# Kernel optimization log

Measured on AMD Instinct MI355X. Metric: run time of the kernel, lower is better.

## Reference

```python
"""Hybrid bidirectional encoder trunk (DEPTH layers) applied to two request groups with the same weights.

Inputs:
  x_prompt (BATCH, SEQ, D_MODEL), x_sample (DEC_BATCH, DEC_SEQ, D_MODEL)
  p_prompt (DEPTH, BATCH, SEQ, PLE_DIM), p_sample (DEPTH, DEC_BATCH, DEC_SEQ, PLE_DIM)
  weights stacked over a leading DEPTH axis.
Outputs: (y_prompt (BATCH, SEQ, D_MODEL), y_sample (DEC_BATCH, DEC_SEQ, D_MODEL)).

Each layer: pre-RMSNorm -> one combined input projection whose columns are split into three
parallel head groups (A: dilated sliding-window softmax attention, B: bidirectional GLA,
C: bidirectional multi-scale retention) -> concat -> one output projection -> residual;
pre-RMSNorm squared-ReLU MLP -> residual; gated per-layer input embedding -> residual.
"""
import jax, jax.numpy as jnp
from jax import lax

D_MODEL = 1024
BATCH = 2
SEQ = 16384
DEPTH = 2
DEC_BATCH = 32
DEC_SEQ = 2048

HEAD_DIM = 64
A_HEADS = 8
A_WIDTH = A_HEADS * HEAD_DIM
A_PATTERNS = ((128, 1), (512, 4), (2048, 16))
ROPE_THETA = 500000.0
ROPE_DIM = HEAD_DIM // 4
B_HEADS = 4
B_KDIM = 32
B_VDIM = 64
B_QK = B_HEADS * B_KDIM
B_WIDTH = B_HEADS * B_VDIM
B_GATE_RANK = 16
B_GATE_TAU = 16.0
B_CHUNK = 64
C_HEADS = 4
C_DIM = 64
C_WIDTH = C_HEADS * C_DIM
C_CHUNK = 128
RET_THETA = 10000.0
IN_SPLITS = (A_WIDTH, A_WIDTH, A_WIDTH,
             B_QK, B_QK, B_WIDTH, B_WIDTH, 2 * B_GATE_RANK,
             C_WIDTH, C_WIDTH, C_WIDTH, C_WIDTH)
N_IN = 3 * A_WIDTH + 2 * B_QK + 2 * B_WIDTH + 2 * B_GATE_RANK + 4 * C_WIDTH
MIX_WIDTH = A_WIDTH + B_WIDTH + C_WIDTH
D_FF = 4 * D_MODEL
PLE_DIM = 256
EPS = 1e-6
NEG = -1e30


def rmsnorm(x, g):
    xf = x.astype(jnp.float32)
    y = xf * lax.rsqrt(jnp.mean(xf * xf, axis=-1, keepdims=True) + EPS)
    return (y * g.astype(jnp.float32)).astype(x.dtype)


def head_rmsnorm(x, g):
    b, s, h, d = x.shape
    return rmsnorm(x, g.reshape(h, d)).reshape(b, s, h * d)


def rotary(x, pos, rot_dim, theta):
    half = rot_dim // 2
    inv_freq = 1.0 / (theta ** (jnp.arange(half, dtype=jnp.float32) * (2.0 / rot_dim)))
    ang = pos[:, None] * inv_freq[None, :]
    cos = jnp.cos(ang)[None, :, None, :]
    sin = jnp.sin(ang)[None, :, None, :]
    x1 = x[..., :half]
    x2 = x[..., half:rot_dim]
    return jnp.concatenate([x1 * cos - x2 * sin, x2 * cos + x1 * sin, x[..., rot_dim:]], axis=-1)


def banded_attention(q, k, v, radius):
    n, L, h, d = q.shape
    w = radius
    nb = -(-L // w)
    lp = nb * w
    qb = jnp.pad(q, ((0, 0), (0, lp - L), (0, 0), (0, 0))).reshape(n, nb, w, h, d)

    def windows(t):
        tb = jnp.pad(t, ((0, 0), (w, lp - L + w), (0, 0), (0, 0))).reshape(n, nb + 2, w, h, d)
        return jnp.concatenate([tb[:, :-2], tb[:, 1:-1], tb[:, 2:]], axis=2)

    kw = windows(k)
    vw = windows(v)
    qpos = jnp.arange(nb)[:, None] * w + jnp.arange(w)[None, :]
    kpos = jnp.arange(nb)[:, None] * w - w + jnp.arange(3 * w)[None, :]
    rel = qpos[:, :, None] - kpos[:, None, :]
    mask = (jnp.abs(rel) <= radius) & (kpos[:, None, :] >= 0) & (kpos[:, None, :] < L)
    s = jnp.einsum('nbqhd,nbkhd->nbhqk', qb, kw)
    s = jnp.where(mask[None, :, None], s, NEG)
    m = jnp.max(s, axis=-1, keepdims=True)
    p = jnp.exp(s - m)
    den = jnp.sum(p, axis=-1, keepdims=True)
    o = jnp.einsum('nbhqk,nbkhd->nbqhd', p, vw) / jnp.swapaxes(den, 2, 3)
    lse = jnp.swapaxes((m + jnp.log(den))[..., 0], 2, 3)
    return o.reshape(n, lp, h, d)[:, :L], lse.reshape(n, lp, h)[:, :L]


def dilated_attention(q, k, v):
    b, s, h, d = q.shape
    outs = []
    lses = []
    for window, dil in A_PATTERNS:
        radius = window // (2 * dil)
        n_sub = s // dil

        def to_res(t):
            return t.reshape(b, n_sub, dil, h, d).transpose(0, 2, 1, 3, 4).reshape(b * dil, n_sub, h, d)

        o, lse = banded_attention(to_res(q), to_res(k), to_res(v), radius)
        outs.append(o.reshape(b, dil, n_sub, h, d).transpose(0, 2, 1, 3, 4).reshape(b, s, h, d))
        lses.append(lse.reshape(b, dil, n_sub, h).transpose(0, 2, 1, 3).reshape(b, s, h))
    wts = jax.nn.softmax(jnp.stack(lses), axis=0)
    return jnp.einsum('gbsh,gbshd->bshd', wts, jnp.stack(outs))


def gla_chunked(q, k, v, log_a, strict):
    bn, s, h, kd = q.shape
    vd = v.shape[-1]
    c = B_CHUNK
    nc = s // c

    def chunks(t):
        return t.reshape(bn, nc, c, h, t.shape[-1]).transpose(1, 0, 3, 2, 4)

    qc, kc, vc = chunks(q), chunks(k), chunks(v)
    bc = jnp.cumsum(chunks(log_a), axis=3)
    idx = jnp.arange(c)
    mask = (idx[None, :] < idx[:, None]) if strict else (idx[None, :] <= idx[:, None])

    def step(state, inp):
        qt, kt, vt, bt = inp
        inter = jnp.einsum('bhtk,bhkv->bhtv', qt * jnp.exp(bt), state)
        diff = bt[:, :, :, None, :] - bt[:, :, None, :, :]
        decay = jnp.exp(jnp.where(mask[:, :, None], diff, NEG))
        att = jnp.einsum('bhtk,bhsk,bhtsk->bhts', qt, kt, decay)
        intra = jnp.einsum('bhts,bhsv->bhtv', att, vt)
        blast = bt[:, :, -1:, :]
        new_state = jnp.exp(blast[:, :, 0, :])[..., None] * state + jnp.einsum(
            'bhsk,bhsv->bhkv', kt * jnp.exp(blast - bt), vt)
        return new_state, inter + intra

    _, o = lax.scan(step, jnp.zeros((bn, h, kd, vd), jnp.float32), (qc, kc, vc, bc))
    return o.transpose(1, 0, 3, 2, 4).reshape(bn, s, h, vd)


def retention_chunked(q, k, v, log_gamma, strict):
    bn, s, h, d = q.shape
    c = C_CHUNK
    nc = s // c
    qc = q.reshape(bn, nc, c, h, d)
    kc = k.reshape(bn, nc, c, h, d)
    vc = v.reshape(bn, nc, c, h, d)
    idx = jnp.arange(c, dtype=jnp.float32)
    rel = idx[:, None] - idx[None, :]
    mask = (rel > 0) if strict else (rel >= 0)
    dmat = jnp.where(mask[None], jnp.exp(jnp.where(mask, rel, 0.0)[None] * log_gamma[:, None, None]), 0.0)
    scores = jnp.einsum('bnthd,bnshd->bnhts', qc, kc) * dmat[None, None]
    intra = jnp.einsum('bnhts,bnshe->bnthe', scores, vc)
    kdec = jnp.exp((c - 1.0 - idx)[None, :] * log_gamma[:, None])
    chunk_kv = jnp.einsum('bnshd,bnshe,hs->nbhde', kc, vc, kdec)
    chunk_decay = jnp.exp(c * log_gamma)[None, :, None, None]

    def step(r, kv):
        return chunk_decay * r + kv, r

    _, r_prev = lax.scan(step, jnp.zeros((bn, h, d, d), jnp.float32), chunk_kv)
    qdec = jnp.exp((idx + 1.0)[None, :] * log_gamma[:, None])
    inter = jnp.einsum('bnthd,nbhde,ht->bnthe', qc, r_prev, qdec)
    return (intra + inter).reshape(bn, s, h, d)


def rev(t):
    return t[:, ::-1]


def trunk_layer(h, ple, ln_mix, w_in, attn_q_norm, attn_k_norm, gla_gate_up, gla_gate_bias,
                gla_out_norm, ret_decay_raw, ret_out_norm, w_out, ln_mlp, w_mlp_in, w_mlp_out,
                ln_pe, w_pe_gate, w_pe_proj):
    bn, s, _ = h.shape
    dt = h.dtype
    f32 = jnp.float32
    u = rmsnorm(h, ln_mix)
    z = (u @ w_in).astype(f32)
    points = []
    acc = 0
    for width in IN_SPLITS[:-1]:
        acc += width
        points.append(acc)
    aq, ak, av, bq, bk, bv, br, bg, cq, ck, cv, cg = jnp.split(z, points, axis=-1)
    pos = jnp.arange(s, dtype=f32)

    aq = rotary(rmsnorm(aq.reshape(bn, s, A_HEADS, HEAD_DIM), attn_q_norm), pos, ROPE_DIM, ROPE_THETA) * (HEAD_DIM ** -0.5)
    ak = rotary(rmsnorm(ak.reshape(bn, s, A_HEADS, HEAD_DIM), attn_k_norm), pos, ROPE_DIM, ROPE_THETA)
    av = av.reshape(bn, s, A_HEADS, HEAD_DIM)
    o_a = dilated_attention(aq, ak, av).reshape(bn, s, A_WIDTH)

    bq = bq.reshape(bn, s, B_HEADS, B_KDIM) * (B_KDIM ** -0.5)
    bk = bk.reshape(bn, s, B_HEADS, B_KDIM)
    bv = bv.reshape(bn, s, B_HEADS, B_VDIM)
    glr = bg.reshape(bn, s, 2, B_GATE_RANK)
    gate_logits = jnp.einsum('bsjr,jrk->jbsk', glr, gla_gate_up.astype(f32)) + gla_gate_bias.astype(f32)[:, None, None, :]
    log_a = (jax.nn.log_sigmoid(gate_logits) / B_GATE_TAU).reshape(2, bn, s, B_HEADS, B_KDIM)
    o_bf = gla_chunked(bq, bk, bv, log_a[0], False)
    o_bb = rev(gla_chunked(rev(bq), rev(bk), rev(bv), rev(log_a[1]), True))
    o_b = head_rmsnorm(o_bf + o_bb, gla_out_norm) * jax.nn.silu(br)

    cq = rotary(cq.reshape(bn, s, C_HEADS, C_DIM), pos, C_DIM, RET_THETA)
    ck = rotary(ck.reshape(bn, s, C_HEADS, C_DIM), pos, C_DIM, RET_THETA) * (C_DIM ** -0.5)
    cv = cv.reshape(bn, s, C_HEADS, C_DIM)
    log_gamma = jax.nn.log_sigmoid(ret_decay_raw.astype(f32))
    o_cf = retention_chunked(cq, ck, cv, log_gamma[0], False)
    o_cb = rev(retention_chunked(rev(cq), rev(ck), rev(cv), log_gamma[1], True))
    o_c = head_rmsnorm(o_cf + o_cb, ret_out_norm) * jax.nn.silu(cg)

    mix = jnp.concatenate([o_a, o_b, o_c], axis=-1).astype(dt)
    h = h + mix @ w_out

    m = rmsnorm(h, ln_mlp)
    h = h + jnp.square(jax.nn.relu(m @ w_mlp_in)) @ w_mlp_out

    gate = jax.nn.sigmoid(rmsnorm(h, ln_pe) @ w_pe_gate)
    return h + gate * (ple @ w_pe_proj)


def run_trunk(x, p, ln_mix, w_in, attn_q_norm, attn_k_norm, gla_gate_up, gla_gate_bias,
              gla_out_norm, ret_decay_raw, ret_out_norm, w_out, ln_mlp, w_mlp_in, w_mlp_out,
              ln_pe, w_pe_gate, w_pe_proj):
    h = x
    for i in range(DEPTH):
        h = trunk_layer(h, p[i], ln_mix[i], w_in[i], attn_q_norm[i], attn_k_norm[i],
                        gla_gate_up[i], gla_gate_bias[i], gla_out_norm[i], ret_decay_raw[i],
                        ret_out_norm[i], w_out[i], ln_mlp[i], w_mlp_in[i], w_mlp_out[i],
                        ln_pe[i], w_pe_gate[i], w_pe_proj[i])
    return h


def setup_inputs(seed: int = 0) -> dict:
    key = jax.random.key(seed)
    ks = jax.random.split(key, 24)
    f32 = jnp.float32

    def nrm(k, shape, scale):
        return jax.random.normal(k, shape, f32) * scale

    ret_base = jnp.log(2.0 ** (5.0 + jnp.arange(C_HEADS, dtype=f32)) - 1.0)
    return {
        'x_prompt': nrm(ks[0], (BATCH, SEQ, D_MODEL), 1.0),
        'x_sample': nrm(ks[1], (DEC_BATCH, DEC_SEQ, D_MODEL), 1.0),
        'p_prompt': nrm(ks[2], (DEPTH, BATCH, SEQ, PLE_DIM), 1.0),
        'p_sample': nrm(ks[3], (DEPTH, DEC_BATCH, DEC_SEQ, PLE_DIM), 1.0),
        'ln_mix': 1.0 + nrm(ks[4], (DEPTH, D_MODEL), 0.02),
        'w_in': nrm(ks[5], (DEPTH, D_MODEL, N_IN), D_MODEL ** -0.5),
        'attn_q_norm': 1.0 + nrm(ks[6], (DEPTH, HEAD_DIM), 0.02),
        'attn_k_norm': 1.0 + nrm(ks[7], (DEPTH, HEAD_DIM), 0.02),
        'gla_gate_up': nrm(ks[8], (DEPTH, 2, B_GATE_RANK, B_QK), B_GATE_RANK ** -0.5),
        'gla_gate_bias': nrm(ks[9], (DEPTH, 2, B_QK), 0.1),
        'gla_out_norm': 1.0 + nrm(ks[10], (DEPTH, B_WIDTH), 0.02),
        'ret_decay_raw': ret_base[None, None, :] + nrm(ks[11], (DEPTH, 2, C_HEADS), 0.1),
        'ret_out_norm': 1.0 + nrm(ks[12], (DEPTH, C_WIDTH), 0.02),
        'w_out': nrm(ks[13], (DEPTH, MIX_WIDTH, D_MODEL), MIX_WIDTH ** -0.5),
        'ln_mlp': 1.0 + nrm(ks[14], (DEPTH, D_MODEL), 0.02),
        'w_mlp_in': nrm(ks[15], (DEPTH, D_MODEL, D_FF), D_MODEL ** -0.5),
        'w_mlp_out': nrm(ks[16], (DEPTH, D_FF, D_MODEL), D_FF ** -0.5),
        'ln_pe': 1.0 + nrm(ks[17], (DEPTH, D_MODEL), 0.02),
        'w_pe_gate': nrm(ks[18], (DEPTH, D_MODEL, D_MODEL), D_MODEL ** -0.5),
        'w_pe_proj': nrm(ks[19], (DEPTH, PLE_DIM, D_MODEL), PLE_DIM ** -0.5),
    }


def reference(x_prompt, x_sample, p_prompt, p_sample, ln_mix, w_in, attn_q_norm, attn_k_norm,
              gla_gate_up, gla_gate_bias, gla_out_norm, ret_decay_raw, ret_out_norm, w_out,
              ln_mlp, w_mlp_in, w_mlp_out, ln_pe, w_pe_gate, w_pe_proj):
    y_prompt = run_trunk(x_prompt, p_prompt, ln_mix, w_in, attn_q_norm, attn_k_norm,
                         gla_gate_up, gla_gate_bias, gla_out_norm, ret_decay_raw, ret_out_norm,
                         w_out, ln_mlp, w_mlp_in, w_mlp_out, ln_pe, w_pe_gate, w_pe_proj)
    y_sample = run_trunk(x_sample, p_sample, ln_mix, w_in, attn_q_norm, attn_k_norm,
                         gla_gate_up, gla_gate_bias, gla_out_norm, ret_decay_raw, ret_out_norm,
                         w_out, ln_mlp, w_mlp_in, w_mlp_out, ln_pe, w_pe_gate, w_pe_proj)
    return (y_prompt, y_sample)
```

## Files before the change

### kernel.hip

```cpp
#include <hip/hip_runtime.h>
#include <hip/hip_cooperative_groups.h>
#include <cstdio>
#include <cstdint>
namespace cg = cooperative_groups;

typedef unsigned short bf16_t;
typedef short bf16x8 __attribute__((ext_vector_type(8)));
typedef float f32x4 __attribute__((ext_vector_type(4)));
typedef unsigned u32x4 __attribute__((ext_vector_type(4)));
typedef unsigned u32x2 __attribute__((ext_vector_type(2)));

constexpr int D = 1024, MG = 32768, NGROUPS = 3, NLAYER = 2;
constexpr int ZW = 3584, DFF = 4096, PLE = 256, NIN = 3360;
constexpr int NTHR = 512;
constexpr int NCH = MG / 64;
constexpr int NCR = MG / 128;
constexpr float EPS = 1e-6f;
constexpr int ZC_AQ = 0, ZC_AK = 512, ZC_AV = 1024, ZC_BQ = 1536, ZC_BK = 1664, ZC_BV = 1792, ZC_BR = 2048,
              ZC_GF = 2304, ZC_GB = 2432, ZC_CQ = 2560, ZC_CK = 2816, ZC_CV = 3072, ZC_CG = 3328;
constexpr size_t WO_IN = 0, WO_OUT = WO_IN + (size_t)ZW * D, WO_MI = WO_OUT + (size_t)D * D, WO_MO = WO_MI + (size_t)DFF * D,
                 WO_PG = WO_MO + (size_t)D * DFF, WO_PP = WO_PG + (size_t)D * D, W_LAYER = WO_PP + (size_t)D * PLE;
constexpr size_t WS_WT = 0;
constexpr size_t WS_TAB = WS_WT + W_LAYER * 2 * NLAYER;
constexpr size_t WS_HB = WS_TAB + (size_t)16384 * 40 * 2 * 4;
constexpr size_t WS_HB1 = WS_HB + (size_t)MG * D * 2;
constexpr size_t WS_SSQ = WS_HB1 + (size_t)MG * D * 2;
constexpr size_t WS_Z = WS_SSQ + (size_t)3 * MG * 16 * 4;
constexpr size_t WS_MIX = WS_Z + (size_t)MG * ZW * 2;
constexpr size_t WS_HID = WS_MIX + (size_t)MG * D * 2;
constexpr size_t WS_PB = WS_HID + (size_t)MG * DFF * 2;
constexpr size_t WS_PLE = WS_PB + (size_t)MG * D * 2;
constexpr size_t WS_GS = WS_PLE + (size_t)NLAYER * MG * PLE * 2;
constexpr size_t WS_GD = WS_GS + (size_t)2 * NCH * 4 * 2048 * 4;
constexpr size_t WS_RS = WS_GD + (size_t)2 * NCH * 4 * 32 * 4;
constexpr size_t WS_BAR = WS_RS + (size_t)2 * NCR * 4 * 4096 * 4;
constexpr size_t WS_END = WS_BAR + 16384;

constexpr int LDS_BYTES = 139264;

extern __shared__ __attribute__((aligned(16))) unsigned char g_lds[];

struct Params {
    const float* x_prompt; const float* x_sample; const float* p_prompt; const float* p_sample;
    const float* ln_mix; const float* w_in; const float* attn_q_norm; const float* attn_k_norm;
    const float* gla_gate_up; const float* gla_gate_bias; const float* gla_out_norm; const float* ret_decay_raw;
    const float* ret_out_norm; const float* w_out; const float* ln_mlp; const float* w_mlp_in; const float* w_mlp_out;
    const float* ln_pe; const float* w_pe_gate; const float* w_pe_proj;
    float* out; unsigned char* ws;
};

typedef float f32x2_t __attribute__((ext_vector_type(2)));
typedef __bf16 bf16x2_t __attribute__((ext_vector_type(2)));
__device__ __forceinline__ unsigned cvt_pk_bf16(float lo, float hi) { const f32x2_t v = {lo, hi}; return __builtin_bit_cast(unsigned, __builtin_convertvector(v, bf16x2_t)); }
__device__ __forceinline__ float bf2f(unsigned short b) { return __uint_as_float(((unsigned)b) << 16); }
__device__ __forceinline__ float bflo(unsigned w) { return __uint_as_float(w << 16); }
__device__ __forceinline__ float bfhi(unsigned w) { return __uint_as_float(w & 0xffff0000u); }
__device__ __forceinline__ bf16x8 pack8(const float (&v)[8]) {
    u32x4 w; w.x = cvt_pk_bf16(v[0], v[1]); w.y = cvt_pk_bf16(v[2], v[3]); w.z = cvt_pk_bf16(v[4], v[5]); w.w = cvt_pk_bf16(v[6], v[7]);
    return __builtin_bit_cast(bf16x8, w);
}
__device__ __forceinline__ void unpack8(bf16x8 b, float (&v)[8]) {
    u32x4 w = __builtin_bit_cast(u32x4, b);
    v[0] = bflo(w.x); v[1] = bfhi(w.x); v[2] = bflo(w.y); v[3] = bfhi(w.y); v[4] = bflo(w.z); v[5] = bfhi(w.z); v[6] = bflo(w.w); v[7] = bfhi(w.w);
}
__device__ __forceinline__ bf16x8 gather8(const bf16_t* base, int stride) {
    bf16x8 r;
#pragma unroll
    for (int j = 0; j < 8; ++j) r[j] = (short)base[j * stride];
    return r;
}
__device__ __forceinline__ bf16x8 ld8f_pack(const float* p) {
    f32x4 a = *(const f32x4*)p, b = *(const f32x4*)(p + 4);
    u32x4 w; w.x = cvt_pk_bf16(a.x, a.y); w.y = cvt_pk_bf16(a.z, a.w); w.z = cvt_pk_bf16(b.x, b.y); w.w = cvt_pk_bf16(b.z, b.w);
    return __builtin_bit_cast(bf16x8, w);
}
__device__ __forceinline__ int opaque_tid() { int t = threadIdx.x; asm volatile("" : "+v"(t)); return t; }
#define LDS_FENCE() asm volatile("s_waitcnt lgkmcnt(0)" ::: "memory")
#define MFMA16(a, b, c) __builtin_amdgcn_mfma_f32_16x16x32_bf16((a), (b), (c), 0, 0, 0)

constexpr int BM = 256, BK = 64, HALF = 128, HT = HALF * BK;
__device__ __forceinline__ int lds_byte(int r, int c) {
    int st = (r >> 4) * 2 + (c >> 5), rr = r & 15, cc = c & 31, ob = rr * 64 + cc * 2;
    return st * 1024 + (ob ^ (((ob >> 9) & 1) << 5));
}
__device__ __forceinline__ void stage_rc(int b, int& R, int& C) {
    int st = b / 1024, sb = b % 1024, swz = sb ^ (((sb >> 9) & 1) << 5);
    R = (st >> 1) * 16 + swz / 64; C = (st & 1) * 32 + (swz % 64) / 2;
}
__device__ __forceinline__ bool tile_of(int L, int nM, int nN, int& pm, int& pn) {
    const int nwg = nM * nN; if (L >= nwg) return false;
    int wgid = L; { const int q = nwg / 8, r = nwg % 8, xcd = wgid % 8, off = wgid / 8; wgid = (xcd < r ? xcd * (q + 1) : r * (q + 1) + (xcd - r) * q) + off; }
    const int nig = 8 * nN, gid = wgid / nig, fm = gid * 8, gsz = (nM - fm) < 8 ? (nM - fm) : 8;
    pm = fm + ((wgid % nig) % gsz); pn = (wgid % nig) / gsz; return true;
}

template <class Epi>
__device__ __forceinline__ void gemm_tile(const bf16_t* __restrict__ A, int lda, const bf16_t* __restrict__ Bt, int ldb, int K, int brow, int bcol, const Epi& epi) {
    const int tid = opaque_tid();
    bf16_t* shm = (bf16_t*)g_lds;
#define SA(b, h) (shm + ((b) * 2 + (h)) * HT)
#define SB(b, h) (shm + (4 + (b) * 2 + (h)) * HT)
#define STAGE(P, BASE, LD, br, kt) do { const int _so = ((br) * (LD) + (kt) * BK) * 2; \
    for (int _i = 0; _i < 2; ++_i) { \
      __builtin_amdgcn_raw_ptr_buffer_load_lds(((&(LD) == &lda) ? rsA : rsB), (__attribute__((address_space(3))) void*)((char*)(P) + wid * 1024 + _i * 8192), 16, \
          ((&(LD) == &lda) ? offA[_i] : offB[_i]), _so, 0, 0); } } while (0)
#define LDA(dst, b, h) for (int m = 0; m < 4; ++m) for (int k = 0; k < 2; ++k) \
    dst[m][k] = *reinterpret_cast<const bf16x8*>((char*)SA(b, h) + lds_byte(wr * 64 + m * 16 + fr, k * 32 + fq * 8))
#define LDB(dst, b, h) for (int n = 0; n < 2; ++n) for (int k = 0; k < 2; ++k) \
    dst[n][k] = *reinterpret_cast<const bf16x8*>((char*)SB(b, h) + lds_byte(wc * 32 + n * 16 + fr, k * 32 + fq * 8))
#define MMA(ai, bj, At, Bt_) do { __builtin_amdgcn_s_setprio(1); \
    for (int m = 0; m < 4; ++m) for (int n = 0; n < 2; ++n) for (int k = 0; k < 2; ++k) \
      acc[ai][bj][m][n] = __builtin_amdgcn_mfma_f32_16x16x32_bf16(At[m][k], Bt_[n][k], acc[ai][bj][m][n], 0, 0, 0); \
    __builtin_amdgcn_s_setprio(0); } while (0)
#define WAIT_V(n) asm volatile("s_waitcnt vmcnt(" #n ")" ::: "memory")
#define WAIT_L(n) asm volatile("s_waitcnt lgkmcnt(" #n ")" ::: "memory")
#define BAR __builtin_amdgcn_s_barrier()
#define SCHED __builtin_amdgcn_sched_barrier(0)
    const int wid = __builtin_amdgcn_readfirstlane(tid >> 6), lane = tid & 63, wr = wid >> 2, wc = wid & 3, fr = lane & 15, fq = lane >> 4;
    f32x4 acc[2][2][4][2] = {};
    bf16x8 At[4][2], B0[2][2], B1[2][2];
    const int nt = K / BK;
    const __amdgpu_buffer_rsrc_t rsA = __builtin_amdgcn_make_buffer_rsrc((void*)A, (short)0, 0x7ffffff0, 0x00020000);
    const __amdgpu_buffer_rsrc_t rsB = __builtin_amdgcn_make_buffer_rsrc((void*)Bt, (short)0, 0x7ffffff0, 0x00020000);
    unsigned offA[2], offB[2];
    for (int _i = 0; _i < 2; ++_i) { int _r, _c; stage_rc(tid * 16 + _i * 8192, _r, _c); offA[_i] = (unsigned)(_r * lda + _c) * 2u; offB[_i] = (unsigned)(_r * ldb + _c) * 2u; }
    STAGE(SB(0, 0), Bt, ldb, bcol, 0); STAGE(SA(0, 0), A, lda, brow, 0);
    STAGE(SB(0, 1), Bt, ldb, bcol + HALF, 0); STAGE(SA(0, 1), A, lda, brow + HALF, 0);
    if (wr == 1) BAR;
    WAIT_V(4); BAR;
    STAGE(SB(1, 0), Bt, ldb, bcol, 1); STAGE(SA(1, 0), A, lda, brow, 1); STAGE(SB(1, 1), Bt, ldb, bcol + HALF, 1);
    WAIT_V(6); BAR;
#pragma unroll 1
    for (int t = 0; t < nt - 2; t += 2) {
        LDB(B0, 0, 0); SCHED; LDA(At, 0, 0); STAGE(SA(1, 1), A, lda, brow + HALF, t + 1);
        WAIT_L(8); BAR; WAIT_L(0); MMA(0, 0, At, B0); BAR; SCHED;
        LDB(B1, 0, 1); STAGE(SB(0, 0), Bt, ldb, bcol, t + 2);
        BAR; WAIT_L(0); MMA(0, 1, At, B1); BAR;
        LDA(At, 0, 1); STAGE(SA(0, 0), A, lda, brow, t + 2);
        BAR; WAIT_L(0); MMA(1, 0, At, B0); BAR; SCHED;
        STAGE(SB(0, 1), Bt, ldb, bcol + HALF, t + 2);
        WAIT_V(6); BAR; MMA(1, 1, At, B1); BAR;
        LDB(B0, 1, 0); SCHED; LDA(At, 1, 0); STAGE(SA(0, 1), A, lda, brow + HALF, t + 2);
        WAIT_L(8); BAR; WAIT_L(0); MMA(0, 0, At, B0); BAR; SCHED;
        LDB(B1, 1, 1); STAGE(SB(1, 0), Bt, ldb, bcol, t + 3);
        BAR; WAIT_L(0); MMA(0, 1, At, B1); BAR;
        LDA(At, 1, 1); STAGE(SA(1, 0), A, lda, brow, t + 3);
        BAR; WAIT_L(0); MMA(1, 0, At, B0); BAR; SCHED;
        STAGE(SB(1, 1), Bt, ldb, bcol + HALF, t + 3);
        WAIT_V(6); BAR; MMA(1, 1, At, B1); BAR;
    }
    { LDB(B0, 0, 0); LDA(At, 0, 0); STAGE(SA(1, 1), A, lda, brow + HALF, nt - 1);
      BAR; WAIT_L(0); MMA(0, 0, At, B0); BAR;
      LDB(B1, 0, 1); BAR; WAIT_L(0); MMA(0, 1, At, B1); BAR;
      LDA(At, 0, 1); WAIT_V(4); BAR; WAIT_L(0); MMA(1, 0, At, B0); MMA(1, 1, At, B1); BAR; }
    { LDB(B0, 1, 0); LDA(At, 1, 0); WAIT_V(2); BAR; WAIT_L(0); MMA(0, 0, At, B0); BAR;
      LDB(B1, 1, 1); WAIT_V(0); BAR; WAIT_L(0); MMA(0, 1, At, B1); BAR;
      LDA(At, 1, 1); BAR; WAIT_L(0); MMA(1, 0, At, B0); MMA(1, 1, At, B1); BAR; }
    if (wr == 0) BAR;
    float* ep = (float*)g_lds;
    __syncthreads();
#pragma unroll
    for (int ai = 0; ai < 2; ++ai) {
        if (ai) __syncthreads();
#pragma unroll
        for (int bj = 0; bj < 2; ++bj)
#pragma unroll
            for (int m = 0; m < 4; ++m)
#pragma unroll
                for (int n = 0; n < 2; ++n)
#pragma unroll
                    for (int j = 0; j < 4; ++j)
                        ep[(wr * 64 + m * 16 + fq * 4 + j) * 260 + bj * HALF + wc * 32 + n * 16 + fr] = acc[ai][bj][m][n][j];
        __syncthreads();
        int lane_e = tid & 63; asm volatile("" : "+v"(lane_e));
        const int row0 = brow + ai * HALF + wid * 16;
        const float rsv = epi.begin(row0, lane_e);
#pragma unroll 4
        for (int i = 0; i < 16; ++i) {
            const f32x4 v = *(const f32x4*)(ep + (wid * 16 + i) * 260 + 4 * lane_e);
            epi.row(v, row0 + i, bcol + 4 * lane_e, lane_e, __shfl(rsv, 4 * i));
        }
    }
    __syncthreads();
#undef SA
#undef SB
#undef STAGE
#undef LDA
#undef LDB
#undef MMA
}

template <class Epi>
__device__ __forceinline__ void gemm_phase(const bf16_t* A, int lda, const bf16_t* Bt, int ldb, int M, int N, int K, const Epi& epi) {
    const int nM = M / BM, nN = N / BM;
    for (int i = 0;; ++i) {
        int pm, pn; if (!tile_of(i * (int)gridDim.x + (int)blockIdx.x, nM, nN, pm, pn)) break;
        gemm_tile(A, lda, Bt, ldb, K, pm * BM, pn * BM, epi);
    }
}

__device__ __forceinline__ float rstd16(const float* ssq, int row0, int lane) {
    const f32x4 q = *(const f32x4*)(ssq + (size_t)(row0 + (lane >> 2)) * 16 + 4 * (lane & 3));
    float s = (q.x + q.y) + (q.z + q.w); s += __shfl_xor(s, 1); s += __shfl_xor(s, 2);
    return rsqrtf(s * (1.0f / D) + EPS);
}
__device__ __forceinline__ float seg_sum16(float s) { s += __shfl_xor(s, 1); s += __shfl_xor(s, 2); s += __shfl_xor(s, 4); s += __shfl_xor(s, 8); return s; }
__device__ __forceinline__ void st4_bf16(bf16_t* d, float a, float b, float c, float e) { u32x2 w; w.x = cvt_pk_bf16(a, b); w.y = cvt_pk_bf16(c, e); *(u32x2*)d = w; }

struct EpiIn {
    bf16_t* Z; const float* ssq; const float* qn; const float* kn; const float* gbias; const float* tab; int smask;
    __device__ __forceinline__ float begin(int row0, int lane) const { return rstd16(ssq, row0, lane); }
    __device__ __forceinline__ void row(f32x4 v, int row, int col, int lane, float rstd) const {
        const int pos = row & smask, c = col & 63, sl = lane & 15;
        bf16_t* dst = Z + (size_t)row * ZW + col;
        if (col < ZC_AV) {
            const bool isq = col < ZC_AK;
            const f32x4 gn = *(const f32x4*)((isq ? qn : kn) + c);
            const float ss = seg_sum16((v.x * v.x + v.y * v.y) + (v.z * v.z + v.w * v.w));
            const float r = rsqrtf(ss * rstd * rstd * (1.0f / 64) + EPS) * rstd * (isq ? 0.125f : 1.0f);
            v.x *= r * gn.x; v.y *= r * gn.y; v.z *= r * gn.z; v.w *= r * gn.w;
            f32x4 pv; pv.x = __shfl_xor(v.x, 2); pv.y = __shfl_xor(v.y, 2); pv.z = __shfl_xor(v.z, 2); pv.w = __shfl_xor(v.w, 2);
            if (sl < 4) {
                const float* cs = tab + (size_t)pos * 80 + 2 * (c & 7);
                const f32x4 t0 = *(const f32x4*)cs, t1 = *(const f32x4*)(cs + 4);
                if (sl < 2) { v.x = v.x * t0.x - pv.x * t0.y; v.y = v.y * t0.z - pv.y * t0.w; v.z = v.z * t1.x - pv.z * t1.y; v.w = v.w * t1.z - pv.w * t1.w; }
                else        { v.x = v.x * t0.x + pv.x * t0.y; v.y = v.y * t0.z + pv.y * t0.w; v.z = v.z * t1.x + pv.z * t1.y; v.w = v.w * t1.z + pv.w * t1.w; }
            }
            st4_bf16(dst, v.x, v.y, v.z, v.w);
        } else if (col >= ZC_GF && col < ZC_CQ) {
            const f32x4 bb = *(const f32x4*)(gbias + (col - ZC_GF));
            float x[4] = {v.x * rstd + bb.x, v.y * rstd + bb.y, v.z * rstd + bb.z, v.w * rstd + bb.w}; unsigned short hb[4];
#pragma unroll
            for (int i = 0; i < 4; ++i) { const float ls = fminf(x[i], 0.f) - __logf(1.0f + __expf(-fabsf(x[i]))); const _Float16 hv = (_Float16)(ls * 0.0625f); hb[i] = __builtin_bit_cast(unsigned short, hv); }
            u32x2 w; w.x = hb[0] | ((unsigned)hb[1] << 16); w.y = hb[2] | ((unsigned)hb[3] << 16);
            *(u32x2*)dst = w;
        } else if (col >= ZC_CQ && col < ZC_CV) {
            const float sc = rstd * ((col >= ZC_CK) ? 0.125f : 1.0f);
            v.x *= sc; v.y *= sc; v.z *= sc; v.w *= sc;
            f32x4 pv; pv.x = __shfl_xor(v.x, 8); pv.y = __shfl_xor(v.y, 8); pv.z = __shfl_xor(v.z, 8); pv.w = __shfl_xor(v.w, 8);
            const float* cs = tab + (size_t)pos * 80 + 16 + 2 * (c & 31);
            const f32x4 t0 = *(const f32x4*)cs, t1 = *(const f32x4*)(cs + 4);
            if (sl < 8) { v.x = v.x * t0.x - pv.x * t0.y; v.y = v.y * t0.z - pv.y * t0.w; v.z = v.z * t1.x - pv.z * t1.y; v.w = v.w * t1.z - pv.w * t1.w; }
            else        { v.x = v.x * t0.x + pv.x * t0.y; v.y = v.y * t0.z + pv.y * t0.w; v.z = v.z * t1.x + pv.z * t1.y; v.w = v.w * t1.z + pv.w * t1.w; }
            st4_bf16(dst, v.x, v.y, v.z, v.w);
        } else {
            const float sc = rstd * ((col >= ZC_BQ && col < ZC_BK) ? 0.17677669529663687f : 1.0f);
            st4_bf16(dst, v.x * sc, v.y * sc, v.z * sc, v.w * sc);
        }
    }
};

struct EpiRes {
    float* H; bf16_t* HB; float* ssq;
    __device__ __forceinline__ float begin(int, int) const { return 0.f; }
    __device__ __forceinline__ void row(f32x4 v, int row, int col, int lane, float) const {
        float* hp = H + (size_t)row * D + col;
        f32x4 h = *(const f32x4*)hp; h += v; *(f32x4*)hp = h;
        st4_bf16(HB + (size_t)row * D + col, h.x, h.y, h.z, h.w);
        const float ss = seg_sum16((h.x * h.x + h.y * h.y) + (h.z * h.z + h.w * h.w));
        if ((lane & 15) == 0) ssq[(size_t)row * 16 + (col >> 6)] = ss;
    }
};

struct EpiMlpIn {
    bf16_t* HID; const float* ssq;
    __device__ __forceinline__ float begin(int row0, int lane) const { return rstd16(ssq, row0, lane); }
    __device__ __forceinline__ void row(f32x4 v, int row, int col, int, float rstd) const {
        const float a = fmaxf(v.x * rstd, 0.f), b = fmaxf(v.y * rstd, 0.f), c = fmaxf(v.z * rstd, 0.f), e = fmaxf(v.w * rstd, 0.f);
        st4_bf16(HID + (size_t)row * DFF + col, a * a, b * b, c * c, e * e);
    }
};

struct EpiPlain {
    bf16_t* O; int ldo;
    __device__ __forceinline__ float begin(int, int) const { return 0.f; }
    __device__ __forceinline__ void row(f32x4 v, int row, int col, int, float) const { st4_bf16(O + (size_t)row * ldo + col, v.x, v.y, v.z, v.w); }
};

struct EpiPeGate {
    float* H; bf16_t* HB; float* ssq_out; const float* ssq_in; const bf16_t* PB;
    __device__ __forceinline__ float begin(int row0, int lane) const { return rstd16(ssq_in, row0, lane); }
    __device__ __forceinline__ void row(f32x4 v, int row, int col, int lane, float rstd) const {
        float* hp = H + (size_t)row * D + col;
        const u32x2 pw = *(const u32x2*)(PB + (size_t)row * D + col);
        f32x4 h = *(const f32x4*)hp;
        h.x += bflo(pw.x) / (1.0f + __expf(-v.x * rstd)); h.y += bfhi(pw.x) / (1.0f + __expf(-v.y * rstd));
        h.z += bflo(pw.y) / (1.0f + __expf(-v.z * rstd)); h.w += bfhi(pw.y) / (1.0f + __expf(-v.w * rstd));
        *(f32x4*)hp = h;
        st4_bf16(HB + (size_t)row * D + col, h.x, h.y, h.z, h.w);
        const float ss = seg_sum16((h.x * h.x + h.y * h.y) + (h.z * h.z + h.w * h.w));
        if ((lane & 15) == 0) ssq_out[(size_t)row * 16 + (col >> 6)] = ss;
    }
};

template <class F>
__device__ __forceinline__ void transpose_item(bf16_t* Wt, int K, int k0, int n0, const F& src) {
    const int tid = opaque_tid();
    float* tile = (float*)g_lds;
#pragma unroll
    for (int i = 0; i < 8; ++i) { const int kk = (tid >> 6) + 8 * i, nn = tid & 63; tile[kk * 65 + nn] = src(k0 + kk, n0 + nn); }
    __syncthreads();
    { const int nn = tid >> 3, kc = tid & 7; float t[8];
#pragma unroll
      for (int j = 0; j < 8; ++j) t[j] = tile[(8 * kc + j) * 65 + nn];
      *(bf16x8*)(Wt + (size_t)(n0 + nn) * K + k0 + 8 * kc) = pack8(t); }
    __syncthreads();
}

__device__ __forceinline__ void phase_weights(const Params& p) {
    bf16_t* WT = (bf16_t*)(p.ws + WS_WT);
    constexpr int I_IN = 16 * (ZW / 64), I_OUT = 16 * 16, I_MI = 16 * 64, I_MO = 64 * 16, I_PG = 16 * 16, I_PP = 4 * 16;
    constexpr int I_L = I_IN + I_OUT + I_MI + I_MO + I_PG + I_PP;
    for (int it = blockIdx.x; it < NLAYER * I_L; it += gridDim.x) {
        const int l = it / I_L; int r = it % I_L;
        bf16_t* W = WT + (size_t)l * W_LAYER;
        if (r < I_IN) {
            const int kb = r / (ZW / 64), nb = r % (ZW / 64);
            const float* w = p.w_in + (size_t)l * D * NIN; const float* g = p.ln_mix + l * D; const float* gu = p.gla_gate_up + (size_t)l * 2 * 16 * 128;
            transpose_item(W + WO_IN, D, kb * 64, nb * 64, [&](int k, int c) -> float {
                float v;
                if (c < ZC_GF) v = w[(size_t)k * NIN + c];
                else if (c < ZC_CQ) { const int j = (c - ZC_GF) >> 7, kk = (c - ZC_GF) & 127; float s = 0.f;
                    for (int rr = 0; rr < 16; ++rr) s += w[(size_t)k * NIN + 2304 + 16 * j + rr] * gu[(j * 16 + rr) * 128 + kk];
                    v = s; }
                else v = w[(size_t)k * NIN + (c - 224)];
                return v * g[k]; });
            continue; }
        r -= I_IN;
        if (r < I_OUT) { const float* w = p.w_out + (size_t)l * D * D;
            transpose_item(W + WO_OUT, D, (r / 16) * 64, (r % 16) * 64, [&](int k, int c) -> float { return w[(size_t)k * D + c]; }); continue; }
        r -= I_OUT;
        if (r < I_MI) { const float* w = p.w_mlp_in + (size_t)l * D * DFF; const float* g = p.ln_mlp + l * D;
            transpose_item(W + WO_MI, D, (r / 64) * 64, (r % 64) * 64, [&](int k, int c) -> float { return w[(size_t)k * DFF + c] * g[k]; }); continue; }
        r -= I_MI;
        if (r < I_MO) { const float* w = p.w_mlp_out + (size_t)l * DFF * D;
            transpose_item(W + WO_MO, DFF, (r / 16) * 64, (r % 16) * 64, [&](int k, int c) -> float { return w[(size_t)k * D + c]; }); continue; }
        r -= I_MO;
        if (r < I_PG) { const float* w = p.w_pe_gate + (size_t)l * D * D; const float* g = p.ln_pe + l * D;
            transpose_item(W + WO_PG, D, (r / 16) * 64, (r % 16) * 64, [&](int k, int c) -> float { return w[(size_t)k * D + c] * g[k]; }); continue; }
        r -= I_PG;
        { const float* w = p.w_pe_proj + (size_t)l * PLE * D;
            transpose_item(W + WO_PP, PLE, (r / 16) * 64, (r % 16) * 64, [&](int k, int c) -> float { return w[(size_t)k * D + c]; }); }
    }
    float* tab = (float*)(p.ws + WS_TAB);
    for (int e = blockIdx.x * NTHR + threadIdx.x; e < 16384 * 40; e += gridDim.x * NTHR) {
        const int pos = e / 40, i = e % 40;
        const double invf = (i < 8) ? exp(-(double)i * (log(500000.0) / 8.0)) : exp(-(double)(i - 8) * (log(10000.0) / 32.0));
        double ang = (double)pos * invf; ang -= 6.283185307179586476925 * floor(ang * 0.15915494309189533577);
        tab[2 * e] = (float)cos(ang); tab[2 * e + 1] = (float)sin(ang);
    }
}

__device__ __forceinline__ void phase_init(const Params& p, int g) {
    const int tid = opaque_tid();
    const float* x = (g == 0) ? p.x_prompt : p.x_sample + (size_t)(g - 1) * MG * D;
    float* H = p.out + (size_t)g * MG * D; bf16_t* HB = (bf16_t*)(p.ws + WS_HB); float* ssq = (float*)(p.ws + WS_SSQ);
    const int lane = tid & 63, gw = blockIdx.x * 8 + (tid >> 6), NGW = gridDim.x * 8;
    for (int row = gw; row < MG; row += NGW) {
#pragma unroll
        for (int j = 0; j < 4; ++j) {
            const f32x4 v = *(const f32x4*)(x + (size_t)row * D + 256 * j + 4 * lane);
            *(f32x4*)(H + (size_t)row * D + 256 * j + 4 * lane) = v;
            u32x2 w; w.x = cvt_pk_bf16(v.x, v.y); w.y = cvt_pk_bf16(v.z, v.w);
            *(u32x2*)(HB + (size_t)row * D + 256 * j + 4 * lane) = w;
            float s = (v.x * v.x + v.y * v.y) + (v.z * v.z + v.w * v.w);
            s += __shfl_xor(s, 1); s += __shfl_xor(s, 2); s += __shfl_xor(s, 4); s += __shfl_xor(s, 8);
            if ((lane & 15) == 0) ssq[(size_t)row * 16 + (lane >> 4) + 4 * j] = s;
        }
    }
    bf16_t* PL = (bf16_t*)(p.ws + WS_PLE);
    for (int l = 0; l < NLAYER; ++l) {
        const float* src = (g == 0) ? p.p_prompt + (size_t)l * MG * PLE : p.p_sample + ((size_t)l * 2 * MG + (size_t)(g - 1) * MG) * PLE;
        bf16_t* dst = PL + (size_t)l * MG * PLE;
        for (size_t e = (size_t)(blockIdx.x * NTHR + tid) * 8; e < (size_t)MG * PLE; e += (size_t)gridDim.x * NTHR * 8)
            *(bf16x8*)(dst + e) = ld8f_pack(src + e);
    }
}

struct AttnLd { bf16x8 ka0, ka1, kb0, kb1; u32x4 v0, v1, v2, v3; };
__device__ __forceinline__ void attn_geom(int f, int r, int n0, int& dsh, int& cb) {
    const int p = f < 12 ? 0 : (f < 18 ? 1 : 2); const int i2 = f - (p == 0 ? 0 : (p == 1 ? 12 : 18));
    dsh = 2 * p; cb = (r >> dsh) + (16 >> dsh) * n0 - 64 + 32 * i2;
}
__device__ __forceinline__ AttnLd attn_load(const bf16_t* __restrict__ zq, int S, int head, int r, int n0, int lane, int f) {
    int dsh, cb; attn_geom(f, r, n0, dsh, cb);
    const int qi = lane & 15, g = lane >> 4, rd = r & ((1 << dsh) - 1), ncls = S >> dsh;
    const int cA = cb + 8 * (qi >> 2) + (qi & 3), cB = cA + 4;
    const int cAc = min(max(cA, 0), ncls - 1), cBc = min(max(cB, 0), ncls - 1);
    const bf16_t* kA = zq + (size_t)(rd + (cAc << dsh)) * ZW + ZC_AK + head * 64 + 8 * g;
    const bf16_t* kB = zq + (size_t)(rd + (cBc << dsh)) * ZW + ZC_AK + head * 64 + 8 * g;
    AttnLd L;
    L.ka0 = *(const bf16x8*)kA; L.ka1 = *(const bf16x8*)(kA + 32); L.kb0 = *(const bf16x8*)kB; L.kb1 = *(const bf16x8*)(kB + 32);
    const int cv0 = cb + (lane >> 3);
    const bf16_t* vb = zq + ZC_AV + head * 64 + 8 * (lane & 7);
    L.v0 = *(const u32x4*)(vb + (size_t)(rd + (min(max(cv0, 0), ncls - 1) << dsh)) * ZW);
    L.v1 = *(const u32x4*)(vb + (size_t)(rd + (min(max(cv0 + 8, 0), ncls - 1) << dsh)) * ZW);
    L.v2 = *(const u32x4*)(vb + (size_t)(rd + (min(max(cv0 + 16, 0), ncls - 1) << dsh)) * ZW);
    L.v3 = *(const u32x4*)(vb + (size_t)(rd + (min(max(cv0 + 24, 0), ncls - 1) << dsh)) * ZW);
    return L;
}
__device__ __forceinline__ void attn_item(const bf16_t* __restrict__ Z, bf16_t* __restrict__ MIX, int S, int it) {
    const int tid = opaque_tid();
    const int wave = tid >> 6, lane = tid & 63, qi = lane & 15, g = lane >> 4;
    const int nbs = S >> 8;
    const int rhalf = it & 1; int t1 = it >> 1; const int nb = t1 % nbs; t1 /= nbs; const int head = t1 & 7, seq = t1 >> 3;
    const int r = rhalf * 8 + wave, n0 = nb * 16;
    const bf16_t* zq = Z + (size_t)seq * S * ZW;
    bf16_t* Vs = (bf16_t*)g_lds + wave * (32 * 68);
    const int pq = r + 16 * (n0 + qi);
    AttnLd cur = attn_load(zq, S, head, r, n0, lane, 0);
    const bf16x8 q0 = *(const bf16x8*)(zq + (size_t)pq * ZW + ZC_AQ + head * 64 + 8 * g);
    const bf16x8 q1 = *(const bf16x8*)(zq + (size_t)pq * ZW + ZC_AQ + head * 64 + 32 + 8 * g);
    float m = -1e30f, lsum = 0.f;
    f32x4 O[4] = {};
#pragma unroll 1
    for (int f = 0; f < 23; ++f) {
        const AttnLd nxt = attn_load(zq, S, head, r, n0, lane, f < 22 ? f + 1 : 22);
        int dsh, cb; attn_geom(f, r, n0, dsh, cb);
        const int ncls = S >> dsh, cq = (r >> dsh) + (16 >> dsh) * (n0 + qi);
        f32x4 sA = {0.f, 0.f, 0.f, 0.f}, sB = {0.f, 0.f, 0.f, 0.f};
        sA = MFMA16(cur.ka0, q0, sA); sA = MFMA16(cur.ka1, q1, sA);
        sB = MFMA16(cur.kb0, q0, sB); sB = MFMA16(cur.kb1, q1, sB);
        LDS_FENCE();
        { bf16_t* d = Vs + (lane >> 3) * 68 + 8 * (lane & 7);
          *(u32x2*)d = (u32x2){cur.v0.x, cur.v0.y}; *(u32x2*)(d + 4) = (u32x2){cur.v0.z, cur.v0.w};
          *(u32x2*)(d + 8 * 68) = (u32x2){cur.v1.x, cur.v1.y}; *(u32x2*)(d + 8 * 68 + 4) = (u32x2){cur.v1.z, cur.v1.w};
          *(u32x2*)(d + 16 * 68) = (u32x2){cur.v2.x, cur.v2.y}; *(u32x2*)(d + 16 * 68 + 4) = (u32x2){cur.v2.z, cur.v2.w};
          *(u32x2*)(d + 24 * 68) = (u32x2){cur.v3.x, cur.v3.y}; *(u32x2*)(d + 24 * 68 + 4) = (u32x2){cur.v3.z, cur.v3.w}; }
        float s[8]; bool ok[8];
#pragma unroll
        for (int j = 0; j < 8; ++j) { const int c = cb + 8 * g + j; const int dd = c - cq;
            ok[j] = (c >= 0) && (c < ncls) && (dd <= 64) && (dd >= -64);
            s[j] = ok[j] ? (j < 4 ? sA[j] : sB[j - 4]) : -1e30f; }
        float mx = fmaxf(fmaxf(fmaxf(s[0], s[1]), fmaxf(s[2], s[3])), fmaxf(fmaxf(s[4], s[5]), fmaxf(s[6], s[7])));
        mx = fmaxf(mx, __shfl_xor(mx, 16)); mx = fmaxf(mx, __shfl_xor(mx, 32));
        const float mn = fmaxf(m, mx), alpha = __expf(m - mn);
        m = mn;
        float pj[8], ps_ = 0.f;
#pragma unroll
        for (int j = 0; j < 8; ++j) { pj[j] = ok[j] ? __expf(s[j] - mn) : 0.f; ps_ += pj[j]; }
        lsum = lsum * alpha + ps_;
        const bf16x8 P = pack8(pj);
#pragma unroll
        for (int nbk = 0; nbk < 4; ++nbk) O[nbk] *= alpha;
        LDS_FENCE();
#pragma unroll
        for (int nbk = 0; nbk < 4; ++nbk) { const bf16x8 vf = gather8(Vs + (8 * g) * 68 + 16 * nbk + qi, 68); O[nbk] = MFMA16(vf, P, O[nbk]); }
        cur = nxt;
    }
    lsum += __shfl_xor(lsum, 16); lsum += __shfl_xor(lsum, 32);
    const float inv = 1.0f / lsum;
    bf16_t* op = MIX + ((size_t)seq * S + pq) * D + head * 64 + 4 * g;
#pragma unroll
    for (int nbk = 0; nbk < 4; ++nbk) { u32x2 w; w.x = cvt_pk_bf16(O[nbk].x * inv, O[nbk].y * inv); w.y = cvt_pk_bf16(O[nbk].z * inv, O[nbk].w * inv); *(u32x2*)(op + 16 * nbk) = w; }
    LDS_FENCE();
}

__device__ __forceinline__ float h2f(unsigned short b) { return (float)__builtin_bit_cast(_Float16, b); }

__device__ __forceinline__ void stage_v4(const bf16_t* __restrict__ Z, size_t tok0, int zc, bf16_t* Vt, int nrows) {
    const int tid = opaque_tid();
    for (int idx = tid; idx < nrows * 32; idx += NTHR) {
        const int t = idx >> 5, ch = idx & 31, hh = ch >> 3, c8 = ch & 7;
        const u32x4 v = *(const u32x4*)(Z + (tok0 + t) * ZW + zc + ch * 8);
        bf16_t* d = Vt + ((size_t)hh * nrows + t) * 68 + c8 * 8;
        *(u32x2*)d = (u32x2){v.x, v.y}; *(u32x2*)(d + 4) = (u32x2){v.z, v.w};
    }
}

__device__ __forceinline__ void gla_cum(const bf16_t* __restrict__ Z, size_t tok0, int h, int dir, int lane, float (&cum)[32], float& tot) {
    const int kk = lane & 31, hf = lane >> 5;
    const bf16_t* src = Z + (tok0 + 32 * hf) * ZW + ZC_GF + dir * 128 + h * 32 + kk;
    float part = 0.f;
#pragma unroll
    for (int i = 0; i < 32; ++i) { cum[i] = h2f(src[(size_t)i * ZW]); part += cum[i]; }
    const float other = __shfl_xor(part, 32);
    tot = part + other;
    if (dir == 0) { float run = hf ? other : 0.f;
#pragma unroll
        for (int i = 0; i < 32; ++i) { run += cum[i]; cum[i] = run; } }
    else { float run = hf ? 0.f : other;
#pragma unroll
        for (int i = 31; i >= 0; --i) { run += cum[i]; cum[i] = run; } }
}

__device__ __forceinline__ void gla1_item(const bf16_t* __restrict__ Z, float* __restrict__ GS, float* __restrict__ GD, int ci) {
    const int tid = opaque_tid();
    __syncthreads();
    const int wave = tid >> 6, lane = tid & 63, qi = lane & 15, g = lane >> 4;
    const int h = wave >> 1, dir = wave & 1;
    const size_t tok0 = (size_t)ci * 64;
    bf16_t* Vt = (bf16_t*)g_lds;
    bf16_t* Ks = (bf16_t*)g_lds + 4 * 64 * 68 + wave * (64 * 36);
    stage_v4(Z, tok0, ZC_BV, Vt, 64);
    float cum[32], tot;
    gla_cum(Z, tok0, h, dir, lane, cum, tot);
    { const int kk = lane & 31, hf = lane >> 5;
      const bf16_t* ksrc = Z + (tok0 + 32 * hf) * ZW + ZC_BK + h * 32 + kk;
#pragma unroll
      for (int i = 0; i < 32; ++i) { const float kv = bf2f(ksrc[(size_t)i * ZW]) * __expf(tot - cum[i]);
          Ks[(32 * hf + i) * 36 + kk] = (bf16_t)(cvt_pk_bf16(kv, 0.f) & 0xffffu); }
      if (hf == 0) GD[(((size_t)dir * NCH + ci) * 4 + h) * 32 + kk] = __expf(tot); }
    __syncthreads();
    f32x4 acc[4][2] = {};
#pragma unroll
    for (int ks = 0; ks < 2; ++ks) {
        bf16x8 bfr[2];
#pragma unroll
        for (int kb = 0; kb < 2; ++kb) bfr[kb] = gather8(Ks + (32 * ks + 8 * g) * 36 + 16 * kb + qi, 36);
#pragma unroll
        for (int eb = 0; eb < 4; ++eb) { const bf16x8 af = gather8(Vt + ((size_t)h * 64 + 32 * ks + 8 * g) * 68 + 16 * eb + qi, 68);
#pragma unroll
            for (int kb = 0; kb < 2; ++kb) acc[eb][kb] = MFMA16(af, bfr[kb], acc[eb][kb]); }
    }
    float* dst = GS + (((size_t)dir * NCH + ci) * 4 + h) * 2048;
#pragma unroll
    for (int eb = 0; eb < 4; ++eb)
#pragma unroll
        for (int kb = 0; kb < 2; ++kb)
#pragma unroll
            for (int i = 0; i < 4; ++i) dst[(16 * eb + 4 * g + i) * 32 + 16 * kb + qi] = acc[eb][kb][i];
    __syncthreads();
}

__device__ __forceinline__ void gla3_item(const bf16_t* __restrict__ Z, const float* __restrict__ GS, bf16_t* __restrict__ MIX, const float* __restrict__ gnorm, int ci) {
    const int tid = opaque_tid();
    __syncthreads();
    const int wave = tid >> 6, lane = tid & 63, qi = lane & 15, g = lane >> 4;
    const size_t tok0 = (size_t)ci * 64;
    bf16_t* Vt = (bf16_t*)g_lds;
    float* CUM = (float*)(g_lds + 4 * 64 * 68 * 2);
    stage_v4(Z, tok0, ZC_BV, Vt, 64);
    { const int h = wave >> 1, dir = wave & 1; float cum[32], tot;
      gla_cum(Z, tok0, h, dir, lane, cum, tot);
      const int kk = lane & 31, hf = lane >> 5; float* cd = CUM + ((size_t)(h * 2 + dir) * 64 + 32 * hf) * 32 + kk;
#pragma unroll
      for (int i = 0; i < 32; ++i) cd[i * 32] = cum[i]; }
    __syncthreads();
    const int h = wave >> 1;
    const float* cF = CUM + (size_t)(h * 2 + 0) * 64 * 32; const float* cB = CUM + (size_t)(h * 2 + 1) * 64 * 32;
#pragma unroll 1
    for (int tbi = 0; tbi < 2; ++tbi) {
        const int t = 16 * (2 * (wave & 1) + tbi) + qi;
        bf16x8 Qf, Qb;
        { float qv[8], a[8], b[8]; unpack8(*(const bf16x8*)(Z + (tok0 + t) * ZW + ZC_BQ + h * 32 + 8 * g), qv);
#pragma unroll
          for (int j = 0; j < 8; ++j) { a[j] = qv[j] * __expf(cF[t * 32 + 8 * g + j]); b[j] = qv[j] * __expf(cB[t * 32 + 8 * g + j]); }
          Qf = pack8(a); Qb = pack8(b); }
        f32x4 acc[4] = {};
        const float* sF = GS + (((size_t)0 * NCH + ci) * 4 + h) * 2048; const float* sB = GS + (((size_t)1 * NCH + ci) * 4 + h) * 2048;
#pragma unroll
        for (int eb = 0; eb < 4; ++eb) { acc[eb] = MFMA16(ld8f_pack(sF + (16 * eb + qi) * 32 + 8 * g), Qf, acc[eb]); acc[eb] = MFMA16(ld8f_pack(sB + (16 * eb + qi) * 32 + 8 * g), Qb, acc[eb]); }
#pragma unroll
        for (int sg = 0; sg < 2; ++sg) {
            f32x4 aF[2], aB[2];
#pragma unroll
            for (int blk = 0; blk < 2; ++blk) {
                const int s = 32 * sg + 8 * (qi >> 2) + (qi & 3) + 4 * blk;
                float kv[8], a[8], b[8]; unpack8(*(const bf16x8*)(Z + (tok0 + s) * ZW + ZC_BK + h * 32 + 8 * g), kv);
#pragma unroll
                for (int j = 0; j < 8; ++j) { a[j] = kv[j] * __expf(-cF[s * 32 + 8 * g + j]); b[j] = kv[j] * __expf(-cB[s * 32 + 8 * g + j]); }
                const f32x4 z4 = {0.f, 0.f, 0.f, 0.f};
                aF[blk] = MFMA16(pack8(a), Qf, z4); aB[blk] = MFMA16(pack8(b), Qb, z4);
            }
            float pj[8];
#pragma unroll
            for (int j = 0; j < 8; ++j) { const int s = 32 * sg + 8 * g + j; pj[j] = (s <= t) ? (j < 4 ? aF[0][j] : aF[1][j - 4]) : (j < 4 ? aB[0][j] : aB[1][j - 4]); }
            const bf16x8 P = pack8(pj);
#pragma unroll
            for (int eb = 0; eb < 4; ++eb) acc[eb] = MFMA16(gather8(Vt + ((size_t)h * 64 + 32 * sg + 8 * g) * 68 + 16 * eb + qi, 68), P, acc[eb]);
        }
        float ss = 0.f;
#pragma unroll
        for (int eb = 0; eb < 4; ++eb) ss += (acc[eb].x * acc[eb].x + acc[eb].y * acc[eb].y) + (acc[eb].z * acc[eb].z + acc[eb].w * acc[eb].w);
        ss += __shfl_xor(ss, 16); ss += __shfl_xor(ss, 32);
        const float rn = rsqrtf(ss * (1.0f / 64) + EPS);
#pragma unroll
        for (int eb = 0; eb < 4; ++eb) { const int e = 16 * eb + 4 * g;
            const u32x2 brw = *(const u32x2*)(Z + (tok0 + t) * ZW + ZC_BR + h * 64 + e);
            const f32x4 gn = *(const f32x4*)(gnorm + h * 64 + e);
            const float b0 = bflo(brw.x), b1 = bfhi(brw.x), b2 = bflo(brw.y), b3 = bfhi(brw.y);
            const float o0 = acc[eb].x * rn * gn.x * (b0 / (1.f + __expf(-b0))), o1 = acc[eb].y * rn * gn.y * (b1 / (1.f + __expf(-b1)));
            const float o2 = acc[eb].z * rn * gn.z * (b2 / (1.f + __expf(-b2))), o3 = acc[eb].w * rn * gn.w * (b3 / (1.f + __expf(-b3)));
            u32x2 w; w.x = cvt_pk_bf16(o0, o1); w.y = cvt_pk_bf16(o2, o3);
            *(u32x2*)(MIX + (tok0 + t) * D + 512 + h * 64 + e) = w; }
    }
    __syncthreads();
}

__device__ __forceinline__ void ret1_item(const bf16_t* __restrict__ Z, float* __restrict__ RS, const float* __restrict__ lgam, int item) {
    const int tid = opaque_tid();
    __syncthreads();
    const int wave = tid >> 6, lane = tid & 63, qi = lane & 15, g = lane >> 4;
    const int ci = item >> 1, hp = item & 1;
    const size_t tok0 = (size_t)ci * 128;
    bf16_t* Vt = (bf16_t*)g_lds;
    bf16_t* Kt = Vt + 2 * 128 * 68;
    for (int idx = tid; idx < 128 * 16 * 2; idx += NTHR) {
        const int which = idx >> 11, r = idx & 2047, t = r >> 4, ch = r & 15, hh = ch >> 3, c8 = ch & 7;
        const u32x4 v = *(const u32x4*)(Z + (tok0 + t) * ZW + (which ? ZC_CK : ZC_CV) + hp * 128 + ch * 8);
        bf16_t* d = (which ? Kt : Vt) + ((size_t)hh * 128 + t) * 68 + c8 * 8;
        *(u32x2*)d = (u32x2){v.x, v.y}; *(u32x2*)(d + 4) = (u32x2){v.z, v.w};
    }
    __syncthreads();
    const int hh = wave >> 2, dir = (wave >> 1) & 1, eh = wave & 1, head = 2 * hp + hh;
    const float lg = lgam[dir * 4 + head];
    f32x4 acc[2][4] = {};
#pragma unroll 1
    for (int ks = 0; ks < 4; ++ks) {
        float w[8];
#pragma unroll
        for (int j = 0; j < 8; ++j) { const int s = 32 * ks + 8 * g + j; w[j] = __expf(lg * (float)(dir ? s : 127 - s)); }
        bf16x8 bfr[4];
#pragma unroll
        for (int db = 0; db < 4; ++db) { float kv[8]; unpack8(gather8(Kt + ((size_t)hh * 128 + 32 * ks + 8 * g) * 68 + 16 * db + qi, 68), kv);
#pragma unroll
            for (int j = 0; j < 8; ++j) kv[j] *= w[j];
            bfr[db] = pack8(kv); }
#pragma unroll
        for (int ebi = 0; ebi < 2; ++ebi) { const bf16x8 af = gather8(Vt + ((size_t)hh * 128 + 32 * ks + 8 * g) * 68 + 16 * (2 * eh + ebi) + qi, 68);
#pragma unroll
            for (int db = 0; db < 4; ++db) acc[ebi][db] = MFMA16(af, bfr[db], acc[ebi][db]); }
    }
    float* dst = RS + (((size_t)dir * NCR + ci) * 4 + head) * 4096;
#pragma unroll
    for (int ebi = 0; ebi < 2; ++ebi)
#pragma unroll
        for (int db = 0; db < 4; ++db)
#pragma unroll
            for (int i = 0; i < 4; ++i) dst[(16 * (2 * eh + ebi) + 4 * g + i) * 64 + 16 * db + qi] = acc[ebi][db][i];
    __syncthreads();
}

__device__ __forceinline__ void ret3_item(const bf16_t* __restrict__ Z, const float* __restrict__ RS, bf16_t* __restrict__ MIX, const float* __restrict__ rnorm, const float* __restrict__ lgam, int ci) {
    const int tid = opaque_tid();
    __syncthreads();
    const int wave = tid >> 6, lane = tid & 63, qi = lane & 15, g = lane >> 4;
    const size_t tok0 = (size_t)ci * 128;
    bf16_t* Vt = (bf16_t*)g_lds;
    stage_v4(Z, tok0, ZC_CV, Vt, 128);
    __syncthreads();
    const int h = wave >> 1;
    const float lg0 = lgam[h], lg1 = lgam[4 + h];
    const float* rF = RS + (((size_t)0 * NCR + ci) * 4 + h) * 4096; const float* rB = RS + (((size_t)1 * NCR + ci) * 4 + h) * 4096;
#pragma unroll 1
    for (int tbi = 0; tbi < 4; ++tbi) {
        const int t = 16 * (4 * (wave & 1) + tbi) + qi;
        const bf16_t* qp = Z + (tok0 + t) * ZW + ZC_CQ + h * 64 + 8 * g;
        const bf16x8 q0 = *(const bf16x8*)qp, q1 = *(const bf16x8*)(qp + 32);
        f32x4 aI[4] = {}, aF[4] = {}, aB[4] = {};
#pragma unroll
        for (int eb = 0; eb < 4; ++eb) {
            const float* pf = rF + (16 * eb + qi) * 64 + 8 * g; const float* pb = rB + (16 * eb + qi) * 64 + 8 * g;
            aF[eb] = MFMA16(ld8f_pack(pf), q0, aF[eb]); aF[eb] = MFMA16(ld8f_pack(pf + 32), q1, aF[eb]);
            aB[eb] = MFMA16(ld8f_pack(pb), q0, aB[eb]); aB[eb] = MFMA16(ld8f_pack(pb + 32), q1, aB[eb]);
        }
#pragma unroll 1
        for (int sg = 0; sg < 4; ++sg) {
            f32x4 sc[2];
#pragma unroll
            for (int blk = 0; blk < 2; ++blk) {
                const int s = 32 * sg + 8 * (qi >> 2) + (qi & 3) + 4 * blk;
                const bf16_t* kp = Z + (tok0 + s) * ZW + ZC_CK + h * 64 + 8 * g;
                f32x4 z4 = {0.f, 0.f, 0.f, 0.f};
                z4 = MFMA16(*(const bf16x8*)kp, q0, z4); z4 = MFMA16(*(const bf16x8*)(kp + 32), q1, z4); sc[blk] = z4;
            }
            float pj[8];
#pragma unroll
            for (int j = 0; j < 8; ++j) { const int s = 32 * sg + 8 * g + j; const int dd = t - s;
                const float dec = (dd >= 0) ? __expf(lg0 * (float)dd) : __expf(lg1 * (float)(-dd));
                pj[j] = (j < 4 ? sc[0][j] : sc[1][j - 4]) * dec; }
            const bf16x8 P = pack8(pj);
#pragma unroll
            for (int eb = 0; eb < 4; ++eb) aI[eb] = MFMA16(gather8(Vt + ((size_t)h * 128 + 32 * sg + 8 * g) * 68 + 16 * eb + qi, 68), P, aI[eb]);
        }
        const float wf = __expf(lg0 * (float)(t + 1)), wb = __expf(lg1 * (float)(128 - t));
        float ss = 0.f;
#pragma unroll
        for (int eb = 0; eb < 4; ++eb) { aI[eb] = aI[eb] + aF[eb] * wf + aB[eb] * wb;
            ss += (aI[eb].x * aI[eb].x + aI[eb].y * aI[eb].y) + (aI[eb].z * aI[eb].z + aI[eb].w * aI[eb].w); }
        ss += __shfl_xor(ss, 16); ss += __shfl_xor(ss, 32);
        const float rn = rsqrtf(ss * (1.0f / 64) + EPS);
#pragma unroll
        for (int eb = 0; eb < 4; ++eb) { const int e = 16 * eb + 4 * g;
            const u32x2 gw = *(const u32x2*)(Z + (tok0 + t) * ZW + ZC_CG + h * 64 + e);
            const f32x4 gn = *(const f32x4*)(rnorm + h * 64 + e);
            const float b0 = bflo(gw.x), b1 = bfhi(gw.x), b2 = bflo(gw.y), b3 = bfhi(gw.y);
            const float o0 = aI[eb].x * rn * gn.x * (b0 / (1.f + __expf(-b0))), o1 = aI[eb].y * rn * gn.y * (b1 / (1.f + __expf(-b1)));
            const float o2 = aI[eb].z * rn * gn.z * (b2 / (1.f + __expf(-b2))), o3 = aI[eb].w * rn * gn.w * (b3 / (1.f + __expf(-b3)));
            u32x2 w; w.x = cvt_pk_bf16(o0, o1); w.y = cvt_pk_bf16(o2, o3);
            *(u32x2*)(MIX + (tok0 + t) * D + 768 + h * 64 + e) = w; }
    }
    __syncthreads();
}

__device__ __forceinline__ void phase_scan(float* __restrict__ GS, const float* __restrict__ GD, float* __restrict__ RS, const float* __restrict__ lgam, int S) {
    const int tid = opaque_tid();
    const int lgn = (S == 16384) ? 1 : 4, nseq = 1 << lgn, ncg = S / 64, ncr = S / 128;
    const int gtid = blockIdx.x * NTHR + tid, gth = gridDim.x * NTHR;
    const int n_gla = 2 * nseq * 4 * 2048, n_ret = 2 * nseq * 4 * 4096;
    for (int idx = gtid; idx < n_gla + n_ret; idx += gth) {
        if (idx < n_gla) {
            const int el = idx & 2047, hh = (idx >> 11) & 3, sq = (idx >> 13) & (nseq - 1), dir = (idx >> 13) >> lgn, kk = el & 31;
            float st = 0.f;
#pragma unroll 8
            for (int i = 0; i < ncg; ++i) { const int c = dir ? ncg - 1 - i : i; const size_t cgi = (size_t)sq * ncg + c;
                float* a = GS + (((size_t)dir * NCH + cgi) * 4 + hh) * 2048 + el; const float dec = GD[(((size_t)dir * NCH + cgi) * 4 + hh) * 32 + kk];
                const float tmp = *a; *a = st; st = dec * st + tmp; }
        } else {
            const int j = idx - n_gla; const int el = j & 4095, hh = (j >> 12) & 3, sq = (j >> 14) & (nseq - 1), dir = (j >> 14) >> lgn;
            const float dec = __expf(128.f * lgam[dir * 4 + hh]);
            float st = 0.f;
#pragma unroll 8
            for (int i = 0; i < ncr; ++i) { const int c = dir ? ncr - 1 - i : i; const size_t cgi = (size_t)sq * ncr + c;
                float* a = RS + (((size_t)dir * NCR + cgi) * 4 + hh) * 4096 + el;
                const float tmp = *a; *a = st; st = dec * st + tmp; }
        }
    }
}

#define XB_TMO      128
#define XB_XCNT(j)  (256  + 64 * (j))
#define XB_XSUB(j)  (1280 + 64 * (j))
#define XB_XGEN(j)  (2304 + 64 * (j))
#define XB_TOP      3328
#define XB_TOPGEN   3392
#define XCD_BAR_WORDS 3456
#define XB_SPIN_CAP (1u << 22)
#define LAS __attribute__((address_space(3)))
__device__ __forceinline__ unsigned xb_ld(unsigned* p)              { return __hip_atomic_load(p, __ATOMIC_RELAXED, __HIP_MEMORY_SCOPE_AGENT); }
__device__ __forceinline__ unsigned xb_add(unsigned* p, unsigned v) { return __hip_atomic_fetch_add(p, v, __ATOMIC_RELAXED, __HIP_MEMORY_SCOPE_AGENT); }
__device__ __forceinline__ unsigned xb_xcc_id() { return (unsigned)__builtin_amdgcn_s_getreg((3 << 11) | 20) & 0xFu; }
#define XB_SPIN(cond, bar) do { unsigned _sp = 0; while (cond) { __builtin_amdgcn_s_sleep(1); \
    if ((++_sp & 255u) == 0u) { if (xb_ld(&(bar)[XB_TMO])) break; if (_sp > XB_SPIN_CAP) { atomicAdd(&(bar)[XB_TMO], 1u); break; } } } } while (0)
struct XcdBarrier { unsigned* bar; unsigned x; volatile LAS unsigned* st; };
__device__ __forceinline__ XcdBarrier xcd_barrier_post(unsigned* bar, volatile LAS unsigned* st) {
    XcdBarrier b; b.bar = bar; b.x = xb_xcc_id(); b.st = st;
    if (threadIdx.x == 0) (void)xb_add(&bar[XB_XCNT(b.x)], 1u);
    return b;
}
__device__ __forceinline__ void xcd_barrier_complete(unsigned* bar, unsigned x, unsigned& nloc, unsigned& nx) {
    const unsigned G = gridDim.x * gridDim.y * gridDim.z;
    unsigned sum, cnt, mine, sp = 0u;
    for (;;) {
        sum = 0u; cnt = 0u; mine = 0u;
#pragma unroll
        for (unsigned j = 0; j < 16; ++j) { const unsigned c = xb_ld(&bar[XB_XCNT(j)]); sum += c; cnt += (c > 0u) ? 1u : 0u; mine = (j == x) ? c : mine; }
        if (sum == G) break;
        __builtin_amdgcn_s_sleep(1);
        if ((++sp & 255u) == 0u) { if (xb_ld(&bar[XB_TMO])) break; if (sp > XB_SPIN_CAP) { atomicAdd(&bar[XB_TMO], 1u); break; } }
    }
    nloc = mine > 0u ? mine : 1u; nx = cnt > 0u ? cnt : 1u;
}
__device__ __forceinline__ void xcd_barrier(const XcdBarrier& b) {
    asm volatile("s_waitcnt vmcnt(0)" ::: "memory");
    __syncthreads();
    if (threadIdx.x == 0) {
        unsigned* bar = b.bar;
        __builtin_amdgcn_s_waitcnt(0);
        unsigned nloc = b.st[0], nx = b.st[1];
        if (nloc == 0u) { xcd_barrier_complete(bar, b.x, nloc, nx); b.st[0] = nloc; b.st[1] = nx; }
        const unsigned old = xb_add(&bar[XB_XSUB(b.x)], 1u);
        const unsigned gen = old / nloc;
        if (old + 1u == (gen + 1u) * nloc) {
            __builtin_amdgcn_fence(__ATOMIC_RELEASE, "agent");
            asm volatile("s_waitcnt vmcnt(0)" ::: "memory");
            const unsigned og = xb_add(&bar[XB_TOP], 1u);
            const unsigned tg = og / nx;
            if (og + 1u == (tg + 1u) * nx) xb_add(&bar[XB_TOPGEN], 1u);
            else XB_SPIN(xb_ld(&bar[XB_TOPGEN]) == tg, bar);
            __builtin_amdgcn_fence(__ATOMIC_ACQUIRE, "agent");
            xb_add(&bar[XB_XGEN(b.x)], 1u);
            asm volatile("s_waitcnt vmcnt(0)" ::: "memory");
        } else {
            XB_SPIN(xb_ld(&bar[XB_XGEN(b.x)]) == gen, bar);
            __builtin_amdgcn_fence(__ATOMIC_ACQUIRE, "agent");
            asm volatile("s_waitcnt vmcnt(0)" ::: "memory");
        }
    }
    __syncthreads();
}

__global__ void __launch_bounds__(NTHR, 2) fwd_mega(Params p) {
    cg::grid_group grid = cg::this_grid();
    unsigned char* ws = p.ws;
    bf16_t* WT = (bf16_t*)(ws + WS_WT); const float* tab = (const float*)(ws + WS_TAB);
    bf16_t* HB0 = (bf16_t*)(ws + WS_HB); bf16_t* HB1 = (bf16_t*)(ws + WS_HB1);
    float* SSQ0 = (float*)(ws + WS_SSQ); float* SSQ1 = SSQ0 + (size_t)MG * 16; float* SSQ2 = SSQ1 + (size_t)MG * 16;
    bf16_t* Z = (bf16_t*)(ws + WS_Z); bf16_t* MIX = (bf16_t*)(ws + WS_MIX); bf16_t* HID = (bf16_t*)(ws + WS_HID);
    bf16_t* PB = (bf16_t*)(ws + WS_PB); bf16_t* PL = (bf16_t*)(ws + WS_PLE);
    float* GS = (float*)(ws + WS_GS); float* GD = (float*)(ws + WS_GD); float* RS = (float*)(ws + WS_RS);
    float* lgam = (float*)(g_lds + LDS_BYTES - 64);

#ifndef NO_P0
    phase_weights(p);
#endif
    unsigned* barw = (unsigned*)(ws + WS_BAR);
    volatile LAS unsigned* bst = (volatile LAS unsigned*)(g_lds + LDS_BYTES - 32);
    if (blockIdx.x == 0) for (int i = threadIdx.x; i < XCD_BAR_WORDS; i += NTHR) barw[i] = 0u;
    if (threadIdx.x < 2) bst[threadIdx.x] = 0u;
    grid.sync();
    const XcdBarrier xb = xcd_barrier_post(barw, bst);
#pragma unroll 1
    for (int g = 0; g < NGROUPS; ++g) {
        const int S = (g == 0) ? 16384 : 2048;
        float* H = p.out + (size_t)g * MG * D;
#ifndef NO_PI
        phase_init(p, g);
#endif
        xcd_barrier(xb);
#pragma unroll 1
        for (int l = 0; l < NLAYER; ++l) {
            const bf16_t* W = WT + (size_t)l * W_LAYER;
            { const int t8 = opaque_tid(); if (t8 < 8) { const float x = p.ret_decay_raw[l * 8 + t8]; lgam[t8] = fminf(x, 0.f) - __logf(1.0f + __expf(-fabsf(x))); } }
            __syncthreads();
            { EpiIn e{Z, SSQ0, p.attn_q_norm + l * 64, p.attn_k_norm + l * 64, p.gla_gate_bias + l * 256, tab, S - 1};
#ifndef NO_P1
#ifndef REP_P1
#define REP_P1 1
#endif
              gemm_phase(HB0, D, W + WO_IN, D, MG, ZW, D, e);
#if REP_P1 > 1
              xcd_barrier(xb); gemm_phase(HB0, D, W + WO_IN, D, MG, ZW, D, e);
#endif
#endif
 }
            xcd_barrier(xb);
#ifndef REP_MIX
#define REP_MIX 1
#endif
            for (int rep_mix = 0; rep_mix < REP_MIX; ++rep_mix) {
            { const int nA = 2048, nG = NCH, nR = 2 * NCR;
              for (int it = blockIdx.x; it < nA + nG + nR; it += gridDim.x) {
#ifndef NO_AT
                  if (it < nA) attn_item(Z, MIX, S, it);
#endif
#ifndef NO_G1
                  if (it >= nA && it < nA + nG) gla1_item(Z, GS, GD, it - nA);
#endif
#ifndef NO_R1
                  if (it >= nA + nG) ret1_item(Z, RS, lgam, it - nA - nG);
#endif
              } }
            xcd_barrier(xb);
#ifndef NO_P3
            phase_scan(GS, GD, RS, lgam, S);
#endif
            xcd_barrier(xb);
            { for (int it = blockIdx.x; it < NCH + NCR; it += gridDim.x) {
#ifndef NO_G3
                  if (it < NCH) gla3_item(Z, GS, MIX, p.gla_out_norm + l * 256, it);
#endif
#ifndef NO_R3
                  if (it >= NCH) ret3_item(Z, RS, MIX, p.ret_out_norm + l * 256, lgam, it - NCH);
#endif
              } }
            xcd_barrier(xb);
            }
#ifndef NO_P5
            { EpiRes e{H, HB1, SSQ1}; gemm_phase(MIX, D, W + WO_OUT, D, MG, D, D, e); }
#endif
            xcd_barrier(xb);
#ifndef NO_P6
            { EpiMlpIn e{HID, SSQ1}; gemm_phase(HB1, D, W + WO_MI, D, MG, DFF, D, e); }
#endif
#ifndef NO_P6B
            { EpiPlain e{PB, D}; gemm_phase(PL + (size_t)l * MG * PLE, PLE, W + WO_PP, PLE, MG, D, PLE, e); }
#endif
            xcd_barrier(xb);
#ifndef NO_P7
            { EpiRes e{H, HB1, SSQ2}; gemm_phase(HID, DFF, W + WO_MO, DFF, MG, D, DFF, e); }
#endif
            xcd_barrier(xb);
#ifndef NO_P9
            { EpiPeGate e{H, HB0, SSQ0, SSQ2, PB}; gemm_phase(HB1, D, W + WO_PG, D, MG, D, D, e); }
#endif
            xcd_barrier(xb);
        }
    }
}

extern "C" void kernel_launch(void* const* d_in, const int* in_sizes, int n_in, void* d_out, int out_size, void* d_ws, size_t ws_size, hipStream_t stream) {
    static int grid_blocks = 0;
    if (!grid_blocks) {
        int dev = 0, cus = 0, per_cu = 0;
        hipGetDevice(&dev);
        hipDeviceGetAttribute(&cus, hipDeviceAttributeMultiprocessorCount, dev);
        hipFuncSetAttribute((const void*)fwd_mega, hipFuncAttributeMaxDynamicSharedMemorySize, LDS_BYTES);
        hipOccupancyMaxActiveBlocksPerMultiprocessor(&per_cu, (const void*)fwd_mega, NTHR, LDS_BYTES);
        if (per_cu < 1) per_cu = 1;
        grid_blocks = cus * 1;
        if (ws_size < WS_END) fprintf(stderr, "kernel_launch: workspace too small: %zu < %zu\n", ws_size, (size_t)WS_END);
    }
    Params p{};
    p.x_prompt = (const float*)d_in[0]; p.x_sample = (const float*)d_in[1]; p.p_prompt = (const float*)d_in[2]; p.p_sample = (const float*)d_in[3];
    p.ln_mix = (const float*)d_in[4]; p.w_in = (const float*)d_in[5]; p.attn_q_norm = (const float*)d_in[6]; p.attn_k_norm = (const float*)d_in[7];
    p.gla_gate_up = (const float*)d_in[8]; p.gla_gate_bias = (const float*)d_in[9]; p.gla_out_norm = (const float*)d_in[10]; p.ret_decay_raw = (const float*)d_in[11];
    p.ret_out_norm = (const float*)d_in[12]; p.w_out = (const float*)d_in[13]; p.ln_mlp = (const float*)d_in[14]; p.w_mlp_in = (const float*)d_in[15]; p.w_mlp_out = (const float*)d_in[16];
    p.ln_pe = (const float*)d_in[17]; p.w_pe_gate = (const float*)d_in[18]; p.w_pe_proj = (const float*)d_in[19];
    p.out = (float*)d_out; p.ws = (unsigned char*)d_ws;
    void* args[] = {&p};
    hipError_t e = hipLaunchCooperativeKernel((const void*)fwd_mega, dim3(grid_blocks), dim3(NTHR), args, LDS_BYTES, stream);
    if (e != hipSuccess) fprintf(stderr, "cooperative launch failed: %s (grid %d)\n", hipGetErrorString(e), grid_blocks);
}
```

Measured before the change: 10.14 ms.

## Keep residual in bf16, restage attention K/V in LDS, use transposed LDS reads

The fp32 residual stream is replaced by bf16-only storage, with fp32 written only in the final layer's PE-gate epilogue. This removes fp32 read/write traffic from every residual epilogue at the cost of rounding the residual to bf16 each step. Attention items now handle two row tiles per wave and stage shared K/V windows in LDS per 256-position block, and they are mapped to XCD-contiguous slots. gather8 switches to ds_read_tr16_b64 transposed LDS loads, GLA/retention hoist state and key fragments out of the inner loops, and the scan unroll is raised.

```diff
diff --git a/kernel.hip b/kernel.hip
--- a/kernel.hip
+++ b/kernel.hip
@@ -63,10 +63,12 @@
     u32x4 w = __builtin_bit_cast(u32x4, b);
     v[0] = bflo(w.x); v[1] = bfhi(w.x); v[2] = bflo(w.y); v[3] = bfhi(w.y); v[4] = bflo(w.z); v[5] = bfhi(w.z); v[6] = bflo(w.w); v[7] = bfhi(w.w);
 }
-__device__ __forceinline__ bf16x8 gather8(const bf16_t* base, int stride) {
-    bf16x8 r;
-#pragma unroll
-    for (int j = 0; j < 8; ++j) r[j] = (short)base[j * stride];
+typedef short v4i16_t __attribute__((ext_vector_type(4)));
+__device__ __forceinline__ bf16x8 gather8(const bf16_t* tile  , int stride, int qi) {
+    const bf16_t* p = tile + (qi >> 2) * stride + 4 * (qi & 3);
+    const v4i16_t lo = __builtin_amdgcn_ds_read_tr16_b64_v4i16((__attribute__((address_space(3))) v4i16_t*)p);
+    const v4i16_t hi = __builtin_amdgcn_ds_read_tr16_b64_v4i16((__attribute__((address_space(3))) v4i16_t*)(p + 4 * stride));
+    bf16x8 r; r[0] = lo[0]; r[1] = lo[1]; r[2] = lo[2]; r[3] = lo[3]; r[4] = hi[0]; r[5] = hi[1]; r[6] = hi[2]; r[7] = hi[3];
     return r;
 }
 __device__ __forceinline__ bf16x8 ld8f_pack(const float* p) {
@@ -251,12 +253,14 @@
 };
 
 struct EpiRes {
-    float* H; bf16_t* HB; float* ssq;
+    const bf16_t* HBin; bf16_t* HBout; float* ssq;
     __device__ __forceinline__ float begin(int, int) const { return 0.f; }
     __device__ __forceinline__ void row(f32x4 v, int row, int col, int lane, float) const {
-        float* hp = H + (size_t)row * D + col;
-        f32x4 h = *(const f32x4*)hp; h += v; *(f32x4*)hp = h;
-        st4_bf16(HB + (size_t)row * D + col, h.x, h.y, h.z, h.w);
+        const u32x2 hw = *(const u32x2*)(HBin + (size_t)row * D + col);
+        f32x4 h = {bflo(hw.x) + v.x, bfhi(hw.x) + v.y, bflo(hw.y) + v.z, bfhi(hw.y) + v.w};
+        u32x2 w; w.x = cvt_pk_bf16(h.x, h.y); w.y = cvt_pk_bf16(h.z, h.w);
+        *(u32x2*)(HBout + (size_t)row * D + col) = w;
+        h.x = bflo(w.x); h.y = bfhi(w.x); h.z = bflo(w.y); h.w = bfhi(w.y);
         const float ss = seg_sum16((h.x * h.x + h.y * h.y) + (h.z * h.z + h.w * h.w));
         if ((lane & 15) == 0) ssq[(size_t)row * 16 + (col >> 6)] = ss;
     }
@@ -278,16 +282,18 @@
 };
 
 struct EpiPeGate {
-    float* H; bf16_t* HB; float* ssq_out; const float* ssq_in; const bf16_t* PB;
+    float* Hout; const bf16_t* HBin; bf16_t* HBout; float* ssq_out; const float* ssq_in; const bf16_t* PB; int write_f32;
     __device__ __forceinline__ float begin(int row0, int lane) const { return rstd16(ssq_in, row0, lane); }
     __device__ __forceinline__ void row(f32x4 v, int row, int col, int lane, float rstd) const {
-        float* hp = H + (size_t)row * D + col;
         const u32x2 pw = *(const u32x2*)(PB + (size_t)row * D + col);
-        f32x4 h = *(const f32x4*)hp;
-        h.x += bflo(pw.x) / (1.0f + __expf(-v.x * rstd)); h.y += bfhi(pw.x) / (1.0f + __expf(-v.y * rstd));
-        h.z += bflo(pw.y) / (1.0f + __expf(-v.z * rstd)); h.w += bfhi(pw.y) / (1.0f + __expf(-v.w * rstd));
-        *(f32x4*)hp = h;
-        st4_bf16(HB + (size_t)row * D + col, h.x, h.y, h.z, h.w);
+        const u32x2 hw = *(const u32x2*)(HBin + (size_t)row * D + col);
+        f32x4 h;
+        h.x = bflo(hw.x) + bflo(pw.x) / (1.0f + __expf(-v.x * rstd)); h.y = bfhi(hw.x) + bfhi(pw.x) / (1.0f + __expf(-v.y * rstd));
+        h.z = bflo(hw.y) + bflo(pw.y) / (1.0f + __expf(-v.z * rstd)); h.w = bfhi(hw.y) + bfhi(pw.y) / (1.0f + __expf(-v.w * rstd));
+        if (write_f32) *(f32x4*)(Hout + (size_t)row * D + col) = h;
+        u32x2 w; w.x = cvt_pk_bf16(h.x, h.y); w.y = cvt_pk_bf16(h.z, h.w);
+        *(u32x2*)(HBout + (size_t)row * D + col) = w;
+        h.x = bflo(w.x); h.y = bfhi(w.x); h.z = bflo(w.y); h.w = bfhi(w.y);
         const float ss = seg_sum16((h.x * h.x + h.y * h.y) + (h.z * h.z + h.w * h.w));
         if ((lane & 15) == 0) ssq_out[(size_t)row * 16 + (col >> 6)] = ss;
     }
@@ -354,15 +360,15 @@
 __device__ __forceinline__ void phase_init(const Params& p, int g) {
     const int tid = opaque_tid();
     const float* x = (g == 0) ? p.x_prompt : p.x_sample + (size_t)(g - 1) * MG * D;
-    float* H = p.out + (size_t)g * MG * D; bf16_t* HB = (bf16_t*)(p.ws + WS_HB); float* ssq = (float*)(p.ws + WS_SSQ);
+    bf16_t* HB = (bf16_t*)(p.ws + WS_HB); float* ssq = (float*)(p.ws + WS_SSQ);
     const int lane = tid & 63, gw = blockIdx.x * 8 + (tid >> 6), NGW = gridDim.x * 8;
     for (int row = gw; row < MG; row += NGW) {
 #pragma unroll
         for (int j = 0; j < 4; ++j) {
-            const f32x4 v = *(const f32x4*)(x + (size_t)row * D + 256 * j + 4 * lane);
-            *(f32x4*)(H + (size_t)row * D + 256 * j + 4 * lane) = v;
+            f32x4 v = *(const f32x4*)(x + (size_t)row * D + 256 * j + 4 * lane);
             u32x2 w; w.x = cvt_pk_bf16(v.x, v.y); w.y = cvt_pk_bf16(v.z, v.w);
             *(u32x2*)(HB + (size_t)row * D + 256 * j + 4 * lane) = w;
+            v.x = bflo(w.x); v.y = bfhi(w.x); v.z = bflo(w.y); v.w = bfhi(w.y);
             float s = (v.x * v.x + v.y * v.y) + (v.z * v.z + v.w * v.w);
             s += __shfl_xor(s, 1); s += __shfl_xor(s, 2); s += __shfl_xor(s, 4); s += __shfl_xor(s, 8);
             if ((lane & 15) == 0) ssq[(size_t)row * 16 + (lane >> 4) + 4 * j] = s;
@@ -399,61 +405,117 @@
     L.v3 = *(const u32x4*)(vb + (size_t)(rd + (min(max(cv0 + 24, 0), ncls - 1) << dsh)) * ZW);
     return L;
 }
+__device__ __forceinline__ bf16x8 attn_softmax_step(const f32x4& sA, const f32x4& sB, int cb, int cq, int ncls, int g, float& m, float& lsum, f32x4 (&O)[4]) {
+    float s[8]; bool ok[8];
+#pragma unroll
+    for (int j = 0; j < 8; ++j) { const int c = cb + 8 * g + j; const int dd = c - cq;
+        ok[j] = (c >= 0) && (c < ncls) && (dd <= 64) && (dd >= -64);
+        s[j] = ok[j] ? (j < 4 ? sA[j] : sB[j - 4]) : -1e30f; }
+    float mx = fmaxf(fmaxf(fmaxf(s[0], s[1]), fmaxf(s[2], s[3])), fmaxf(fmaxf(s[4], s[5]), fmaxf(s[6], s[7])));
+    mx = fmaxf(mx, __shfl_xor(mx, 16)); mx = fmaxf(mx, __shfl_xor(mx, 32));
+    const float mn = fmaxf(m, mx), alpha = __expf(m - mn);
+    m = mn;
+    float pj[8], ps_ = 0.f;
+#pragma unroll
+    for (int j = 0; j < 8; ++j) { pj[j] = ok[j] ? __expf(s[j] - mn) : 0.f; ps_ += pj[j]; }
+    lsum = lsum * alpha + ps_;
+#pragma unroll
+    for (int nbk = 0; nbk < 4; ++nbk) O[nbk] *= alpha;
+    return pack8(pj);
+}
+__device__ __forceinline__ void attn_lds_step(const bf16_t* Kt, const bf16_t* Vt, int rowb, const bf16x8& q0, const bf16x8& q1, int cb, int cq, int ncls,
+                                              int qi, int g, float& m, float& lsum, f32x4 (&O)[4]) {
+    const bf16_t* kA = Kt + (rowb + 8 * (qi >> 2) + (qi & 3)) * 72 + 8 * g;
+    const bf16x8 ka0 = *(const bf16x8*)kA, ka1 = *(const bf16x8*)(kA + 32), kb0 = *(const bf16x8*)(kA + 4 * 72), kb1 = *(const bf16x8*)(kA + 4 * 72 + 32);
+    f32x4 sA = {0.f, 0.f, 0.f, 0.f}, sB = {0.f, 0.f, 0.f, 0.f};
+    sA = MFMA16(ka0, q0, sA); sA = MFMA16(ka1, q1, sA);
+    sB = MFMA16(kb0, q0, sB); sB = MFMA16(kb1, q1, sB);
+    const bf16x8 P = attn_softmax_step(sA, sB, cb, cq, ncls, g, m, lsum, O);
+#pragma unroll
+    for (int nbk = 0; nbk < 4; ++nbk) O[nbk] = MFMA16(gather8(Vt + (rowb + 8 * g) * 68 + 16 * nbk, 68, qi), P, O[nbk]);
+}
+__device__ __forceinline__ void attn_stage(const bf16_t* __restrict__ zq, int head, bf16_t* Kt, bf16_t* Vt, int nrows, int c0, int ncls, int rd, int dsh, int tid) {
+    for (int idx = tid; idx < nrows * 16; idx += NTHR) {
+        const int i = idx >> 4, ch = idx & 15, isv = ch >> 3, c8 = ch & 7;
+        const int c = min(max(c0 + i, 0), ncls - 1);
+        const u32x4 v = *(const u32x4*)(zq + (size_t)(rd + (c << dsh)) * ZW + (isv ? ZC_AV : ZC_AK) + head * 64 + 8 * c8);
+        if (isv) { bf16_t* d = Vt + i * 68 + 8 * c8; *(u32x2*)d = (u32x2){v.x, v.y}; *(u32x2*)(d + 4) = (u32x2){v.z, v.w}; }
+        else *(u32x4*)(Kt + i * 72 + 8 * c8) = v;
+    }
+}
 __device__ __forceinline__ void attn_item(const bf16_t* __restrict__ Z, bf16_t* __restrict__ MIX, int S, int it) {
     const int tid = opaque_tid();
+    __syncthreads();
     const int wave = tid >> 6, lane = tid & 63, qi = lane & 15, g = lane >> 4;
-    const int nbs = S >> 8;
-    const int rhalf = it & 1; int t1 = it >> 1; const int nb = t1 % nbs; t1 /= nbs; const int head = t1 & 7, seq = t1 >> 3;
-    const int r = rhalf * 8 + wave, n0 = nb * 16;
+    const int nblk = S >> 8;
+    const int pb = it % nblk; const int t1 = it / nblk; const int head = t1 & 7, seq = t1 >> 3;
+    const int P0 = pb * 256, n0 = pb * 16;
     const bf16_t* zq = Z + (size_t)seq * S * ZW;
+    bf16_t* Kt = (bf16_t*)g_lds;
+    bf16_t* Vt = (bf16_t*)(g_lds + 57600);
     bf16_t* Vs = (bf16_t*)g_lds + wave * (32 * 68);
-    const int pq = r + 16 * (n0 + qi);
-    AttnLd cur = attn_load(zq, S, head, r, n0, lane, 0);
-    const bf16x8 q0 = *(const bf16x8*)(zq + (size_t)pq * ZW + ZC_AQ + head * 64 + 8 * g);
-    const bf16x8 q1 = *(const bf16x8*)(zq + (size_t)pq * ZW + ZC_AQ + head * 64 + 32 + 8 * g);
-    float m = -1e30f, lsum = 0.f;
-    f32x4 O[4] = {};
+    int rt[2]; rt[0] = 4 * (wave >> 1) + (wave & 1); rt[1] = rt[0] + 2;
+    bf16x8 q0[2], q1[2]; float m[2] = {-1e30f, -1e30f}, lsum[2] = {0.f, 0.f}; f32x4 O[2][4] = {};
+#pragma unroll
+    for (int ti = 0; ti < 2; ++ti) { const bf16_t* qp = zq + (size_t)(P0 + rt[ti] + 16 * qi) * ZW + ZC_AQ + head * 64 + 8 * g; q0[ti] = *(const bf16x8*)qp; q1[ti] = *(const bf16x8*)(qp + 32); }
+    {
+        bf16_t* Vs1 = Vs + 8 * (32 * 68);
+        AttnLd cur0 = attn_load(zq, S, head, rt[0], n0, lane, 18), cur1 = attn_load(zq, S, head, rt[1], n0, lane, 18);
 #pragma unroll 1
-    for (int f = 0; f < 23; ++f) {
-        const AttnLd nxt = attn_load(zq, S, head, r, n0, lane, f < 22 ? f + 1 : 22);
-        int dsh, cb; attn_geom(f, r, n0, dsh, cb);
-        const int ncls = S >> dsh, cq = (r >> dsh) + (16 >> dsh) * (n0 + qi);
-        f32x4 sA = {0.f, 0.f, 0.f, 0.f}, sB = {0.f, 0.f, 0.f, 0.f};
-        sA = MFMA16(cur.ka0, q0, sA); sA = MFMA16(cur.ka1, q1, sA);
-        sB = MFMA16(cur.kb0, q0, sB); sB = MFMA16(cur.kb1, q1, sB);
+        for (int f = 18; f < 23; ++f) {
+            const AttnLd nxt0 = attn_load(zq, S, head, rt[0], n0, lane, f < 22 ? f + 1 : 22), nxt1 = attn_load(zq, S, head, rt[1], n0, lane, f < 22 ? f + 1 : 22);
+            const int cb = n0 - 64 + 32 * (f - 18), ncls = S >> 4, cq = n0 + qi;
+            f32x4 sA0 = {0.f, 0.f, 0.f, 0.f}, sB0 = {0.f, 0.f, 0.f, 0.f}, sA1 = {0.f, 0.f, 0.f, 0.f}, sB1 = {0.f, 0.f, 0.f, 0.f};
+            sA0 = MFMA16(cur0.ka0, q0[0], sA0); sA1 = MFMA16(cur1.ka0, q0[1], sA1); sB0 = MFMA16(cur0.kb0, q0[0], sB0); sB1 = MFMA16(cur1.kb0, q0[1], sB1);
+            sA0 = MFMA16(cur0.ka1, q1[0], sA0); sA1 = MFMA16(cur1.ka1, q1[1], sA1); sB0 = MFMA16(cur0.kb1, q1[0], sB0); sB1 = MFMA16(cur1.kb1, q1[1], sB1);
+            LDS_FENCE();
+            { bf16_t* d = Vs + (lane >> 3) * 68 + 8 * (lane & 7);
+              *(u32x2*)d = (u32x2){cur0.v0.x, cur0.v0.y}; *(u32x2*)(d + 4) = (u32x2){cur0.v0.z, cur0.v0.w};
+              *(u32x2*)(d + 8 * 68) = (u32x2){cur0.v1.x, cur0.v1.y}; *(u32x2*)(d + 8 * 68 + 4) = (u32x2){cur0.v1.z, cur0.v1.w};
+              *(u32x2*)(d + 16 * 68) = (u32x2){cur0.v2.x, cur0.v2.y}; *(u32x2*)(d + 16 * 68 + 4) = (u32x2){cur0.v2.z, cur0.v2.w};
+              *(u32x2*)(d + 24 * 68) = (u32x2){cur0.v3.x, cur0.v3.y}; *(u32x2*)(d + 24 * 68 + 4) = (u32x2){cur0.v3.z, cur0.v3.w};
+              d = Vs1 + (lane >> 3) * 68 + 8 * (lane & 7);
+              *(u32x2*)d = (u32x2){cur1.v0.x, cur1.v0.y}; *(u32x2*)(d + 4) = (u32x2){cur1.v0.z, cur1.v0.w};
+              *(u32x2*)(d + 8 * 68) = (u32x2){cur1.v1.x, cur1.v1.y}; *(u32x2*)(d + 8 * 68 + 4) = (u32x2){cur1.v1.z, cur1.v1.w};
+              *(u32x2*)(d + 16 * 68) = (u32x2){cur1.v2.x, cur1.v2.y}; *(u32x2*)(d + 16 * 68 + 4) = (u32x2){cur1.v2.z, cur1.v2.w};
+              *(u32x2*)(d + 24 * 68) = (u32x2){cur1.v3.x, cur1.v3.y}; *(u32x2*)(d + 24 * 68 + 4) = (u32x2){cur1.v3.z, cur1.v3.w}; }
+            const bf16x8 P0_ = attn_softmax_step(sA0, sB0, cb, cq, ncls, g, m[0], lsum[0], O[0]);
+            const bf16x8 P1_ = attn_softmax_step(sA1, sB1, cb, cq, ncls, g, m[1], lsum[1], O[1]);
+            LDS_FENCE();
+#pragma unroll
+            for (int nbk = 0; nbk < 4; ++nbk) { O[0][nbk] = MFMA16(gather8(Vs + (8 * g) * 68 + 16 * nbk, 68, qi), P0_, O[0][nbk]); O[1][nbk] = MFMA16(gather8(Vs1 + (8 * g) * 68 + 16 * nbk, 68, qi), P1_, O[1][nbk]); }
+            cur0 = nxt0; cur1 = nxt1;
+        }
         LDS_FENCE();
-        { bf16_t* d = Vs + (lane >> 3) * 68 + 8 * (lane & 7);
-          *(u32x2*)d = (u32x2){cur.v0.x, cur.v0.y}; *(u32x2*)(d + 4) = (u32x2){cur.v0.z, cur.v0.w};
-          *(u32x2*)(d + 8 * 68) = (u32x2){cur.v1.x, cur.v1.y}; *(u32x2*)(d + 8 * 68 + 4) = (u32x2){cur.v1.z, cur.v1.w};
-          *(u32x2*)(d + 16 * 68) = (u32x2){cur.v2.x, cur.v2.y}; *(u32x2*)(d + 16 * 68 + 4) = (u32x2){cur.v2.z, cur.v2.w};
-          *(u32x2*)(d + 24 * 68) = (u32x2){cur.v3.x, cur.v3.y}; *(u32x2*)(d + 24 * 68 + 4) = (u32x2){cur.v3.z, cur.v3.w}; }
-        float s[8]; bool ok[8];
-#pragma unroll
-        for (int j = 0; j < 8; ++j) { const int c = cb + 8 * g + j; const int dd = c - cq;
-            ok[j] = (c >= 0) && (c < ncls) && (dd <= 64) && (dd >= -64);
-            s[j] = ok[j] ? (j < 4 ? sA[j] : sB[j - 4]) : -1e30f; }
-        float mx = fmaxf(fmaxf(fmaxf(s[0], s[1]), fmaxf(s[2], s[3])), fmaxf(fmaxf(s[4], s[5]), fmaxf(s[6], s[7])));
-        mx = fmaxf(mx, __shfl_xor(mx, 16)); mx = fmaxf(mx, __shfl_xor(mx, 32));
-        const float mn = fmaxf(m, mx), alpha = __expf(m - mn);
-        m = mn;
-        float pj[8], ps_ = 0.f;
-#pragma unroll
-        for (int j = 0; j < 8; ++j) { pj[j] = ok[j] ? __expf(s[j] - mn) : 0.f; ps_ += pj[j]; }
-        lsum = lsum * alpha + ps_;
-        const bf16x8 P = pack8(pj);
-#pragma unroll
-        for (int nbk = 0; nbk < 4; ++nbk) O[nbk] *= alpha;
-        LDS_FENCE();
-#pragma unroll
-        for (int nbk = 0; nbk < 4; ++nbk) { const bf16x8 vf = gather8(Vs + (8 * g) * 68 + 16 * nbk + qi, 68); O[nbk] = MFMA16(vf, P, O[nbk]); }
-        cur = nxt;
-    }
-    lsum += __shfl_xor(lsum, 16); lsum += __shfl_xor(lsum, 32);
-    const float inv = 1.0f / lsum;
-    bf16_t* op = MIX + ((size_t)seq * S + pq) * D + head * 64 + 4 * g;
-#pragma unroll
-    for (int nbk = 0; nbk < 4; ++nbk) { u32x2 w; w.x = cvt_pk_bf16(O[nbk].x * inv, O[nbk].y * inv); w.y = cvt_pk_bf16(O[nbk].z * inv, O[nbk].w * inv); *(u32x2*)(op + 16 * nbk) = w; }
-    LDS_FENCE();
+    }
+    __syncthreads();
+    attn_stage(zq, head, Kt, Vt, 400, P0 - 64, S, 0, 0, tid);
+    __syncthreads();
+#pragma unroll 1
+    for (int i2 = 0; i2 < 12; ++i2) {
+        attn_lds_step(Kt, Vt, rt[0] + 32 * i2, q0[0], q1[0], P0 + rt[0] - 64 + 32 * i2, P0 + rt[0] + 16 * qi, S, qi, g, m[0], lsum[0], O[0]);
+        attn_lds_step(Kt, Vt, rt[1] + 32 * i2, q0[1], q1[1], P0 + rt[1] - 64 + 32 * i2, P0 + rt[1] + 16 * qi, S, qi, g, m[1], lsum[1], O[1]);
+    }
+#pragma unroll
+    for (int rho = 0; rho < 2; ++rho) {
+        __syncthreads();
+        attn_stage(zq, head, Kt, Vt, 200, (P0 >> 2) - 64, S >> 2, 2 * rho, 2, tid);
+        attn_stage(zq, head, Kt + 200 * 72, Vt + 200 * 68, 200, (P0 >> 2) - 64, S >> 2, 2 * rho + 1, 2, tid);
+        __syncthreads();
+        const int r = rt[rho], cls = (r & 3) - 2 * rho, c0 = (P0 >> 2) + (r >> 2);
+#pragma unroll 2
+        for (int i2 = 0; i2 < 6; ++i2)
+            attn_lds_step(Kt + cls * 200 * 72, Vt + cls * 200 * 68, (r >> 2) + 32 * i2, q0[rho], q1[rho], c0 - 64 + 32 * i2, c0 + 4 * qi, S >> 2, qi, g, m[rho], lsum[rho], O[rho]);
+    }
+#pragma unroll
+    for (int ti = 0; ti < 2; ++ti) {
+        float l = lsum[ti]; l += __shfl_xor(l, 16); l += __shfl_xor(l, 32);
+        const float inv = 1.0f / l;
+        bf16_t* op = MIX + ((size_t)seq * S + P0 + rt[ti] + 16 * qi) * D + head * 64 + 4 * g;
+#pragma unroll
+        for (int nbk = 0; nbk < 4; ++nbk) st4_bf16(op + 16 * nbk, O[ti][nbk].x * inv, O[ti][nbk].y * inv, O[ti][nbk].z * inv, O[ti][nbk].w * inv);
+    }
+    __syncthreads();
 }
 
 __device__ __forceinline__ float h2f(unsigned short b) { return (float)__builtin_bit_cast(_Float16, b); }
@@ -507,9 +569,9 @@
     for (int ks = 0; ks < 2; ++ks) {
         bf16x8 bfr[2];
 #pragma unroll
-        for (int kb = 0; kb < 2; ++kb) bfr[kb] = gather8(Ks + (32 * ks + 8 * g) * 36 + 16 * kb + qi, 36);
-#pragma unroll
-        for (int eb = 0; eb < 4; ++eb) { const bf16x8 af = gather8(Vt + ((size_t)h * 64 + 32 * ks + 8 * g) * 68 + 16 * eb + qi, 68);
+        for (int kb = 0; kb < 2; ++kb) bfr[kb] = gather8(Ks + (32 * ks + 8 * g) * 36 + 16 * kb , 36, qi);
+#pragma unroll
+        for (int eb = 0; eb < 4; ++eb) { const bf16x8 af = gather8(Vt + ((size_t)h * 64 + 32 * ks + 8 * g) * 68 + 16 * eb , 68, qi);
 #pragma unroll
             for (int kb = 0; kb < 2; ++kb) acc[eb][kb] = MFMA16(af, bfr[kb], acc[eb][kb]); }
     }
@@ -539,6 +601,21 @@
     __syncthreads();
     const int h = wave >> 1;
     const float* cF = CUM + (size_t)(h * 2 + 0) * 64 * 32; const float* cB = CUM + (size_t)(h * 2 + 1) * 64 * 32;
+    const float* sF = GS + (((size_t)0 * NCH + ci) * 4 + h) * 2048; const float* sB = GS + (((size_t)1 * NCH + ci) * 4 + h) * 2048;
+    bf16x8 SFf[4], SBf[4];
+#pragma unroll
+    for (int eb = 0; eb < 4; ++eb) { SFf[eb] = ld8f_pack(sF + (16 * eb + qi) * 32 + 8 * g); SBf[eb] = ld8f_pack(sB + (16 * eb + qi) * 32 + 8 * g); }
+    bf16x8 KFf[2][2], KBf[2][2];
+#pragma unroll
+    for (int sg = 0; sg < 2; ++sg)
+#pragma unroll
+        for (int blk = 0; blk < 2; ++blk) {
+            const int s = 32 * sg + 8 * (qi >> 2) + (qi & 3) + 4 * blk;
+            float kv[8], a[8], b[8]; unpack8(*(const bf16x8*)(Z + (tok0 + s) * ZW + ZC_BK + h * 32 + 8 * g), kv);
+#pragma unroll
+            for (int j = 0; j < 8; ++j) { a[j] = kv[j] * __expf(-cF[s * 32 + 8 * g + j]); b[j] = kv[j] * __expf(-cB[s * 32 + 8 * g + j]); }
+            KFf[sg][blk] = pack8(a); KBf[sg][blk] = pack8(b);
+        }
 #pragma unroll 1
     for (int tbi = 0; tbi < 2; ++tbi) {
         const int t = 16 * (2 * (wave & 1) + tbi) + qi;
@@ -548,27 +625,22 @@
           for (int j = 0; j < 8; ++j) { a[j] = qv[j] * __expf(cF[t * 32 + 8 * g + j]); b[j] = qv[j] * __expf(cB[t * 32 + 8 * g + j]); }
           Qf = pack8(a); Qb = pack8(b); }
         f32x4 acc[4] = {};
-        const float* sF = GS + (((size_t)0 * NCH + ci) * 4 + h) * 2048; const float* sB = GS + (((size_t)1 * NCH + ci) * 4 + h) * 2048;
-#pragma unroll
-        for (int eb = 0; eb < 4; ++eb) { acc[eb] = MFMA16(ld8f_pack(sF + (16 * eb + qi) * 32 + 8 * g), Qf, acc[eb]); acc[eb] = MFMA16(ld8f_pack(sB + (16 * eb + qi) * 32 + 8 * g), Qb, acc[eb]); }
+#pragma unroll
+        for (int eb = 0; eb < 4; ++eb) { acc[eb] = MFMA16(SFf[eb], Qf, acc[eb]); acc[eb] = MFMA16(SBf[eb], Qb, acc[eb]); }
 #pragma unroll
         for (int sg = 0; sg < 2; ++sg) {
             f32x4 aF[2], aB[2];
 #pragma unroll
             for (int blk = 0; blk < 2; ++blk) {
-                const int s = 32 * sg + 8 * (qi >> 2) + (qi & 3) + 4 * blk;
-                float kv[8], a[8], b[8]; unpack8(*(const bf16x8*)(Z + (tok0 + s) * ZW + ZC_BK + h * 32 + 8 * g), kv);
-#pragma unroll
-                for (int j = 0; j < 8; ++j) { a[j] = kv[j] * __expf(-cF[s * 32 + 8 * g + j]); b[j] = kv[j] * __expf(-cB[s * 32 + 8 * g + j]); }
                 const f32x4 z4 = {0.f, 0.f, 0.f, 0.f};
-                aF[blk] = MFMA16(pack8(a), Qf, z4); aB[blk] = MFMA16(pack8(b), Qb, z4);
+                aF[blk] = MFMA16(KFf[sg][blk], Qf, z4); aB[blk] = MFMA16(KBf[sg][blk], Qb, z4);
             }
             float pj[8];
 #pragma unroll
             for (int j = 0; j < 8; ++j) { const int s = 32 * sg + 8 * g + j; pj[j] = (s <= t) ? (j < 4 ? aF[0][j] : aF[1][j - 4]) : (j < 4 ? aB[0][j] : aB[1][j - 4]); }
             const bf16x8 P = pack8(pj);
 #pragma unroll
-            for (int eb = 0; eb < 4; ++eb) acc[eb] = MFMA16(gather8(Vt + ((size_t)h * 64 + 32 * sg + 8 * g) * 68 + 16 * eb + qi, 68), P, acc[eb]);
+            for (int eb = 0; eb < 4; ++eb) acc[eb] = MFMA16(gather8(Vt + ((size_t)h * 64 + 32 * sg + 8 * g) * 68 + 16 * eb , 68, qi), P, acc[eb]);
         }
         float ss = 0.f;
 #pragma unroll
@@ -613,12 +685,12 @@
         for (int j = 0; j < 8; ++j) { const int s = 32 * ks + 8 * g + j; w[j] = __expf(lg * (float)(dir ? s : 127 - s)); }
         bf16x8 bfr[4];
 #pragma unroll
-        for (int db = 0; db < 4; ++db) { float kv[8]; unpack8(gather8(Kt + ((size_t)hh * 128 + 32 * ks + 8 * g) * 68 + 16 * db + qi, 68), kv);
+        for (int db = 0; db < 4; ++db) { float kv[8]; unpack8(gather8(Kt + ((size_t)hh * 128 + 32 * ks + 8 * g) * 68 + 16 * db , 68, qi), kv);
 #pragma unroll
             for (int j = 0; j < 8; ++j) kv[j] *= w[j];
             bfr[db] = pack8(kv); }
 #pragma unroll
-        for (int ebi = 0; ebi < 2; ++ebi) { const bf16x8 af = gather8(Vt + ((size_t)hh * 128 + 32 * ks + 8 * g) * 68 + 16 * (2 * eh + ebi) + qi, 68);
+        for (int ebi = 0; ebi < 2; ++ebi) { const bf16x8 af = gather8(Vt + ((size_t)hh * 128 + 32 * ks + 8 * g) * 68 + 16 * (2 * eh + ebi) , 68, qi);
 #pragma unroll
             for (int db = 0; db < 4; ++db) acc[ebi][db] = MFMA16(af, bfr[db], acc[ebi][db]); }
     }
@@ -643,6 +715,10 @@
     const int h = wave >> 1;
     const float lg0 = lgam[h], lg1 = lgam[4 + h];
     const float* rF = RS + (((size_t)0 * NCR + ci) * 4 + h) * 4096; const float* rB = RS + (((size_t)1 * NCR + ci) * 4 + h) * 4096;
+    bf16x8 RF[4][2], RB[4][2];
+#pragma unroll
+    for (int eb = 0; eb < 4; ++eb) { const float* pf = rF + (16 * eb + qi) * 64 + 8 * g; const float* pb = rB + (16 * eb + qi) * 64 + 8 * g;
+        RF[eb][0] = ld8f_pack(pf); RF[eb][1] = ld8f_pack(pf + 32); RB[eb][0] = ld8f_pack(pb); RB[eb][1] = ld8f_pack(pb + 32); }
 #pragma unroll 1
     for (int tbi = 0; tbi < 4; ++tbi) {
         const int t = 16 * (4 * (wave & 1) + tbi) + qi;
@@ -651,9 +727,8 @@
         f32x4 aI[4] = {}, aF[4] = {}, aB[4] = {};
 #pragma unroll
         for (int eb = 0; eb < 4; ++eb) {
-            const float* pf = rF + (16 * eb + qi) * 64 + 8 * g; const float* pb = rB + (16 * eb + qi) * 64 + 8 * g;
-            aF[eb] = MFMA16(ld8f_pack(pf), q0, aF[eb]); aF[eb] = MFMA16(ld8f_pack(pf + 32), q1, aF[eb]);
-            aB[eb] = MFMA16(ld8f_pack(pb), q0, aB[eb]); aB[eb] = MFMA16(ld8f_pack(pb + 32), q1, aB[eb]);
+            aF[eb] = MFMA16(RF[eb][0], q0, aF[eb]); aF[eb] = MFMA16(RF[eb][1], q1, aF[eb]);
+            aB[eb] = MFMA16(RB[eb][0], q0, aB[eb]); aB[eb] = MFMA16(RB[eb][1], q1, aB[eb]);
         }
 #pragma unroll 1
         for (int sg = 0; sg < 4; ++sg) {
@@ -672,7 +747,7 @@
                 pj[j] = (j < 4 ? sc[0][j] : sc[1][j - 4]) * dec; }
             const bf16x8 P = pack8(pj);
 #pragma unroll
-            for (int eb = 0; eb < 4; ++eb) aI[eb] = MFMA16(gather8(Vt + ((size_t)h * 128 + 32 * sg + 8 * g) * 68 + 16 * eb + qi, 68), P, aI[eb]);
+            for (int eb = 0; eb < 4; ++eb) aI[eb] = MFMA16(gather8(Vt + ((size_t)h * 128 + 32 * sg + 8 * g) * 68 + 16 * eb , 68, qi), P, aI[eb]);
         }
         const float wf = __expf(lg0 * (float)(t + 1)), wb = __expf(lg1 * (float)(128 - t));
         float ss = 0.f;
@@ -703,7 +778,7 @@
         if (idx < n_gla) {
             const int el = idx & 2047, hh = (idx >> 11) & 3, sq = (idx >> 13) & (nseq - 1), dir = (idx >> 13) >> lgn, kk = el & 31;
             float st = 0.f;
-#pragma unroll 8
+#pragma unroll 16
             for (int i = 0; i < ncg; ++i) { const int c = dir ? ncg - 1 - i : i; const size_t cgi = (size_t)sq * ncg + c;
                 float* a = GS + (((size_t)dir * NCH + cgi) * 4 + hh) * 2048 + el; const float dec = GD[(((size_t)dir * NCH + cgi) * 4 + hh) * 32 + kk];
                 const float tmp = *a; *a = st; st = dec * st + tmp; }
@@ -711,7 +786,7 @@
             const int j = idx - n_gla; const int el = j & 4095, hh = (j >> 12) & 3, sq = (j >> 14) & (nseq - 1), dir = (j >> 14) >> lgn;
             const float dec = __expf(128.f * lgam[dir * 4 + hh]);
             float st = 0.f;
-#pragma unroll 8
+#pragma unroll 16
             for (int i = 0; i < ncr; ++i) { const int c = dir ? ncr - 1 - i : i; const size_t cgi = (size_t)sq * ncr + c;
                 float* a = RS + (((size_t)dir * NCR + cgi) * 4 + hh) * 4096 + el;
                 const float tmp = *a; *a = st; st = dec * st + tmp; }
@@ -830,11 +905,14 @@
 #define REP_MIX 1
 #endif
             for (int rep_mix = 0; rep_mix < REP_MIX; ++rep_mix) {
-            { const int nA = 2048, nG = NCH, nR = 2 * NCR;
-              for (int it = blockIdx.x; it < nA + nG + nR; it += gridDim.x) {
+            { const int nA = 1024, nG = NCH, nR = 2 * NCR;
 #ifndef NO_AT
-                  if (it < nA) attn_item(Z, MIX, S, it);
-#endif
+              if ((gridDim.x & 7) == 0) {
+                  const int per = nA / 8, slots = gridDim.x / 8;
+                  for (int k = blockIdx.x / 8; k < per; k += slots) attn_item(Z, MIX, S, per * (blockIdx.x & 7) + k);
+              } else { for (int it = blockIdx.x; it < nA; it += gridDim.x) attn_item(Z, MIX, S, it); }
+#endif
+              for (int it = nA + blockIdx.x; it < nA + nG + nR; it += gridDim.x) {
 #ifndef NO_G1
                   if (it >= nA && it < nA + nG) gla1_item(Z, GS, GD, it - nA);
 #endif
@@ -858,7 +936,7 @@
             xcd_barrier(xb);
             }
 #ifndef NO_P5
-            { EpiRes e{H, HB1, SSQ1}; gemm_phase(MIX, D, W + WO_OUT, D, MG, D, D, e); }
+            { EpiRes e{HB0, HB1, SSQ1}; gemm_phase(MIX, D, W + WO_OUT, D, MG, D, D, e); }
 #endif
             xcd_barrier(xb);
 #ifndef NO_P6
@@ -869,11 +947,11 @@
 #endif
             xcd_barrier(xb);
 #ifndef NO_P7
-            { EpiRes e{H, HB1, SSQ2}; gemm_phase(HID, DFF, W + WO_MO, DFF, MG, D, DFF, e); }
+            { EpiRes e{HB1, HB1, SSQ2}; gemm_phase(HID, DFF, W + WO_MO, DFF, MG, D, DFF, e); }
 #endif
             xcd_barrier(xb);
 #ifndef NO_P9
-            { EpiPeGate e{H, HB0, SSQ0, SSQ2, PB}; gemm_phase(HB1, D, W + WO_PG, D, MG, D, D, e); }
+            { EpiPeGate e{H, HB1, HB0, SSQ0, SSQ2, PB, l == NLAYER - 1}; gemm_phase(HB1, D, W + WO_PG, D, MG, D, D, e); }
 #endif
             xcd_barrier(xb);
         }
```

Result: faster. 9.252 ms (-8.8%).
